# Performance work log

Measured on AMD Instinct MI355X. Metric: run time of the kernel, lower is better.

## Reference

```python
import numpy as np
import jax
import jax.numpy as jnp
from jax import lax


D_MODEL = 1024
BATCH = 8
SEQ = 2048
DEPTH = 2

HEAD_DIM = 64
A_HEADS = D_MODEL // (4 * HEAD_DIM)
IDX_HEADS = 4
IDX_DIM = 64
DSA_TOPK = 256
B_HEADS = D_MODEL // (2 * HEAD_DIM)
B_WIDTH = B_HEADS * HEAD_DIM
DECAY_LORA = 64
AAA_LORA = 64
GATE_LORA = 128
GN_EPS = 64e-5
C_HEADS = D_MODEL // (4 * HEAD_DIM)
CMP_LEN = 32
CMP_STRIDE = 16
CMP_HID = 256
SEL_LEN = 64
SEL_TOPN = 16
WIN = 512
Q_BLOCK = 128
ROPE_THETA = 10000.0
NORM_EPS = 1e-6
NEG = -1e30
MIX_WIDTH = A_HEADS * HEAD_DIM + B_WIDTH + C_HEADS * HEAD_DIM
A_COLS = (A_HEADS * HEAD_DIM, HEAD_DIM, HEAD_DIM, IDX_HEADS * IDX_DIM, IDX_DIM, IDX_HEADS)
B_COLS = (B_WIDTH, B_WIDTH, B_WIDTH, DECAY_LORA, AAA_LORA, GATE_LORA)
C_COLS = (C_HEADS * HEAD_DIM, 6 * HEAD_DIM, 3 * C_HEADS)
IN_COLS = sum(A_COLS) + sum(B_COLS) + sum(C_COLS)
FFN_HIDDEN = ((8 * D_MODEL // 3 + 255) // 256) * 256


def rms_norm(x, g, eps=NORM_EPS):
    xf = x.astype(jnp.float32)
    y = xf * lax.rsqrt(jnp.mean(xf * xf, axis=-1, keepdims=True) + eps)
    return (y * g.astype(jnp.float32)).astype(x.dtype)


def rope(x, pos):
    half = x.shape[-1] // 2
    inv = ROPE_THETA ** (-jnp.arange(half, dtype=jnp.float32) / half)
    ang = pos.astype(jnp.float32)[..., None] * inv
    cos, sin = jnp.cos(ang), jnp.sin(ang)
    xf = x.astype(jnp.float32)
    x1, x2 = xf[..., :half], xf[..., half:]
    return jnp.concatenate([x1 * cos - x2 * sin, x2 * cos + x1 * sin], axis=-1).astype(x.dtype)


def split_cols(z, sizes):
    return jnp.split(z, np.cumsum(sizes)[:-1].tolist(), axis=-1)


def attend(q, k, v, valid):
    s = jnp.einsum('bqhd,bqkd->bqhk', q, k, preferred_element_type=jnp.float32) * HEAD_DIM ** -0.5
    s = jnp.where(valid[:, :, None, :], s, -jnp.inf)
    p = jax.nn.softmax(s, axis=-1).astype(v.dtype)
    return jnp.einsum('bqhk,bqkd->bqhd', p, v)


def dsa_mixer(q, k, v, iq, ik, iw, q_g, k_g):
    B, T = q.shape[:2]
    pos = jnp.arange(T)
    q = rope(rms_norm(q, q_g), pos[:, None])
    k = rope(rms_norm(k, k_g), pos)
    iq = rope(iq, pos[:, None]).astype(jnp.float32)
    ik = rope(ik, pos).astype(jnp.float32)
    iw = iw.astype(jnp.float32)
    topk = min(DSA_TOPK, T // 4)

    def block(i):
        t0 = i * Q_BLOCK
        tq = t0 + jnp.arange(Q_BLOCK)
        qb = lax.dynamic_slice_in_dim(q, t0, Q_BLOCK, axis=1)
        iqb = lax.dynamic_slice_in_dim(iq, t0, Q_BLOCK, axis=1)
        iwb = lax.dynamic_slice_in_dim(iw, t0, Q_BLOCK, axis=1)
        score = jnp.einsum('bqh,bqhs->bqs', iwb,
                           jax.nn.relu(jnp.einsum('bqhd,bsd->bqhs', iqb, ik)))
        score = jnp.where(pos[None, None, :] <= tq[None, :, None], score, -jnp.inf)
        _, idx = lax.top_k(score, topk)
        ks = jax.vmap(lambda kb, ib: kb[ib])(k, idx)
        vs = jax.vmap(lambda vb, ib: vb[ib])(v, idx)
        return attend(qb, ks, vs, idx <= tq[None, :, None])

    o = lax.map(block, jnp.arange(T // Q_BLOCK))
    return jnp.moveaxis(o, 0, 1).reshape(B, T, A_HEADS * HEAD_DIM)


def rwkv7_mixer(zb, mu, w0, w2, a0, a2, g2, k_k, k_a, r_k, ln_w, ln_b):
    B, T, _ = zb.shape
    f32 = jnp.float32
    z_prev = jnp.pad(zb, ((0, 0), (1, 0), (0, 0)))[:, :-1]
    z = zb + (z_prev - zb) * mu
    r, k, v, wd, ad, gd = split_cols(z, B_COLS)
    w_log = -jax.nn.softplus(-(w0 + jnp.tanh(wd) @ w2).astype(f32)) - 0.5
    decay = jnp.exp(-jnp.exp(w_log))
    a = jax.nn.sigmoid((a0 + ad @ a2).astype(f32))
    g = jax.nn.sigmoid(gd) @ g2
    hs = lambda t: t.reshape(B, T, B_HEADS, HEAD_DIM)
    kk = hs((k * k_k).astype(f32))
    kk = kk / jnp.maximum(jnp.linalg.norm(kk, axis=-1, keepdims=True), 1e-12)
    k = hs(k.astype(f32) * (1.0 + (a - 1.0) * k_a))
    r, v, a, decay = hs(r.astype(f32)), hs(v.astype(f32)), hs(a), hs(decay)

    def step(S, inp):
        r_t, w_t, k_t, v_t, kk_t, a_t = inp
        sa = jnp.einsum('bhij,bhj->bhi', S, kk_t)
        S = (S * w_t[:, :, None, :] - sa[..., None] * (kk_t * a_t)[:, :, None, :]
             + v_t[..., None] * k_t[:, :, None, :])
        return S, jnp.einsum('bhij,bhj->bhi', S, r_t)

    xs = tuple(jnp.moveaxis(t, 1, 0) for t in (r, decay, k, v, kk, a))
    S0 = jnp.zeros((B, B_HEADS, HEAD_DIM, HEAD_DIM), f32)
    _, y = lax.scan(step, S0, xs)
    y = jnp.moveaxis(y, 0, 1)
    mean = jnp.mean(y, axis=-1, keepdims=True)
    var = jnp.mean((y - mean) ** 2, axis=-1, keepdims=True)
    y = ((y - mean) * lax.rsqrt(var + GN_EPS)).reshape(B, T, B_WIDTH) * ln_w + ln_b
    bonus = jnp.sum(r * k * r_k, axis=-1, keepdims=True) * v
    y = (y + bonus.reshape(B, T, B_WIDTH)) * g
    return y.astype(zb.dtype)


def nsa_mixer(q, kc, vc, ks, vs, kw, vw, gates, q_g, k_g, pe, w1, w2):
    B, T = q.shape[:2]
    f32 = jnp.float32
    pos = jnp.arange(T)
    scale = HEAD_DIM ** -0.5
    q = rope(rms_norm(q, q_g), pos[:, None])
    n_cmp = (T - CMP_LEN) // CMP_STRIDE + 1
    starts = np.arange(n_cmp) * CMP_STRIDE
    end_pos = starts + CMP_LEN - 1
    blk_idx = starts[:, None] + np.arange(CMP_LEN)[None, :]

    def compress(x, j):
        blk = x[:, blk_idx] + pe[j]
        h = jax.nn.gelu(blk.reshape(B, n_cmp, CMP_LEN * HEAD_DIM) @ w1[j])
        return h @ w2[j]

    k_cmp = rope(rms_norm(compress(kc, 0), k_g), jnp.asarray(end_pos))
    v_cmp = compress(vc, 1)
    s = jnp.einsum('bthd,bnd->bhtn', q, k_cmp, preferred_element_type=f32) * scale
    cmp_valid = jnp.asarray(end_pos)[None, :] <= pos[:, None]
    p = jax.nn.softmax(jnp.where(cmp_valid, s, NEG), axis=-1) * cmp_valid
    o_cmp = jnp.einsum('bhtn,bnd->bthd', p.astype(vc.dtype), v_cmp)
    n_blk = T // SEL_LEN
    sel_start = np.arange(n_blk) * SEL_LEN
    overlap = ((starts[:, None] <= sel_start[None, :] + SEL_LEN - 1)
               & (end_pos[:, None] >= sel_start[None, :])).astype(np.float32)
    imp = jnp.einsum('bhtn,nj->btj', p, jnp.asarray(overlap))
    blk = jnp.arange(n_blk)
    cur = pos // SEL_LEN
    admissible = blk[None, :] * SEL_LEN <= pos[:, None]
    forced = (blk[None, :] == 0) | (blk[None, :] == cur[:, None]) | (blk[None, :] == cur[:, None] - 1)
    imp = jnp.where(admissible, jnp.where(forced, jnp.inf, imp), -jnp.inf)
    top_n = min(SEL_TOPN, n_blk)
    _, sel = lax.top_k(imp, top_n)
    ks = rope(rms_norm(ks, k_g), pos)
    kw = rope(rms_norm(kw, k_g), pos)
    ks_blk = ks.reshape(B, n_blk, SEL_LEN, HEAD_DIM)
    vs_blk = vs.reshape(B, n_blk, SEL_LEN, HEAD_DIM)
    kw_pad = jnp.pad(kw, ((0, 0), (WIN, 0), (0, 0)))
    vw_pad = jnp.pad(vw, ((0, 0), (WIN, 0), (0, 0)))
    in_blk = jnp.arange(SEL_LEN)

    def block(i):
        t0 = i * Q_BLOCK
        tq = t0 + jnp.arange(Q_BLOCK)
        qb = lax.dynamic_slice_in_dim(q, t0, Q_BLOCK, axis=1)
        selb = lax.dynamic_slice_in_dim(sel, t0, Q_BLOCK, axis=1)
        kg = jax.vmap(lambda kb, ib: kb[ib])(ks_blk, selb).reshape(B, Q_BLOCK, top_n * SEL_LEN, HEAD_DIM)
        vg = jax.vmap(lambda vb, ib: vb[ib])(vs_blk, selb).reshape(B, Q_BLOCK, top_n * SEL_LEN, HEAD_DIM)
        kpos = (selb[..., None] * SEL_LEN + in_blk).reshape(B, Q_BLOCK, top_n * SEL_LEN)
        o_slc = attend(qb, kg, vg, kpos <= tq[None, :, None])
        kwb = lax.dynamic_slice_in_dim(kw_pad, t0, WIN + Q_BLOCK, axis=1)
        vwb = lax.dynamic_slice_in_dim(vw_pad, t0, WIN + Q_BLOCK, axis=1)
        wpos = t0 - WIN + jnp.arange(WIN + Q_BLOCK)
        wvalid = ((wpos[None, :] <= tq[:, None]) & (wpos[None, :] > tq[:, None] - WIN)
                  & (wpos[None, :] >= 0))
        sw = jnp.einsum('bqhd,bkd->bqhk', qb, kwb, preferred_element_type=f32) * scale
        sw = jnp.where(wvalid[None, :, None, :], sw, -jnp.inf)
        o_win = jnp.einsum('bqhk,bkd->bqhd', jax.nn.softmax(sw, axis=-1).astype(vwb.dtype), vwb)
        return o_slc, o_win

    o_slc, o_win = lax.map(block, jnp.arange(T // Q_BLOCK))
    unblock = lambda o: jnp.moveaxis(o, 0, 1).reshape(B, T, C_HEADS, HEAD_DIM)
    g = jax.nn.sigmoid(gates.astype(f32)).reshape(B, T, C_HEADS, 3)
    o = g[..., 0:1] * o_cmp + g[..., 1:2] * unblock(o_slc) + g[..., 2:3] * unblock(o_win)
    return o.reshape(B, T, C_HEADS * HEAD_DIM).astype(q.dtype)


def setup_inputs(seed: int = 0) -> dict:
    key = jax.random.key(seed)
    ks = iter(jax.random.split(key, 32))
    nrm = lambda shape, s: jax.random.normal(next(ks), shape, jnp.float32) * s
    L, D = DEPTH, D_MODEL
    return {
        'x': nrm((BATCH, SEQ, D), 1.0),
        'c': nrm((BATCH, D), 1.0),
        'ada_w': nrm((L, D, 6 * D), 0.5 * D ** -0.5),
        'ada_b': nrm((L, 6 * D), 0.01),
        'norm1_g': 1.0 + nrm((L, D), 0.02),
        'w_in': nrm((L, D, IN_COLS), D ** -0.5),
        'dsa_q_g': 1.0 + nrm((L, HEAD_DIM), 0.02),
        'dsa_k_g': 1.0 + nrm((L, HEAD_DIM), 0.02),
        'rwkv_mu': jax.random.uniform(next(ks), (L, sum(B_COLS)), jnp.float32),
        'rwkv_w0': nrm((L, B_WIDTH), 0.5),
        'rwkv_w2': nrm((L, DECAY_LORA, B_WIDTH), DECAY_LORA ** -0.5),
        'rwkv_a0': nrm((L, B_WIDTH), 0.1),
        'rwkv_a2': nrm((L, AAA_LORA, B_WIDTH), AAA_LORA ** -0.5),
        'rwkv_g2': nrm((L, GATE_LORA, B_WIDTH), GATE_LORA ** -0.5),
        'rwkv_k_k': 0.85 + nrm((L, B_WIDTH), 0.05),
        'rwkv_k_a': 1.0 + nrm((L, B_WIDTH), 0.05),
        'rwkv_r_k': nrm((L, B_HEADS, HEAD_DIM), 0.1),
        'rwkv_ln_w': 1.0 + nrm((L, B_WIDTH), 0.02),
        'rwkv_ln_b': nrm((L, B_WIDTH), 0.01),
        'nsa_q_g': 1.0 + nrm((L, HEAD_DIM), 0.02),
        'nsa_k_g': 1.0 + nrm((L, HEAD_DIM), 0.02),
        'nsa_pe': nrm((L, 2, CMP_LEN, HEAD_DIM), 0.02),
        'nsa_w1': nrm((L, 2, CMP_LEN * HEAD_DIM, CMP_HID), (CMP_LEN * HEAD_DIM) ** -0.5),
        'nsa_w2': nrm((L, 2, CMP_HID, HEAD_DIM), CMP_HID ** -0.5),
        'w_out': nrm((L, MIX_WIDTH, D), MIX_WIDTH ** -0.5),
        'norm2_g': 1.0 + nrm((L, D), 0.02),
        'ffn_wi': nrm((L, D, 2 * FFN_HIDDEN), D ** -0.5),
        'ffn_wo': nrm((L, FFN_HIDDEN, D), FFN_HIDDEN ** -0.5),
    }


def reference(x, c, ada_w, ada_b, norm1_g, w_in, dsa_q_g, dsa_k_g, rwkv_mu, rwkv_w0, rwkv_w2,
              rwkv_a0, rwkv_a2, rwkv_g2, rwkv_k_k, rwkv_k_a, rwkv_r_k, rwkv_ln_w, rwkv_ln_b,
              nsa_q_g, nsa_k_g, nsa_pe, nsa_w1, nsa_w2, w_out, norm2_g, ffn_wi, ffn_wo):
    B, T, _ = x.shape
    for l in range(DEPTH):
        mod = jax.nn.silu(c) @ ada_w[l] + ada_b[l]
        sh1, sc1, g1, sh2, sc2, g2 = jnp.split(mod[:, None, :], 6, axis=-1)
        h = rms_norm(x, norm1_g[l]) * (1.0 + sc1) + sh1
        z = h @ w_in[l]
        za, zb, zc = split_cols(z, (sum(A_COLS), sum(B_COLS), sum(C_COLS)))
        qa, ka, va, iq, ik, iw = split_cols(za, A_COLS)
        o_a = dsa_mixer(qa.reshape(B, T, A_HEADS, HEAD_DIM), ka, va,
                        iq.reshape(B, T, IDX_HEADS, IDX_DIM), ik, iw, dsa_q_g[l], dsa_k_g[l])
        o_b = rwkv7_mixer(zb, rwkv_mu[l], rwkv_w0[l], rwkv_w2[l], rwkv_a0[l], rwkv_a2[l], rwkv_g2[l],
                          rwkv_k_k[l], rwkv_k_a[l], rwkv_r_k[l], rwkv_ln_w[l], rwkv_ln_b[l])
        qc, kvc, gc = split_cols(zc, C_COLS)
        kc, vc, ksl, vsl, kwn, vwn = jnp.split(kvc, 6, axis=-1)
        o_c = nsa_mixer(qc.reshape(B, T, C_HEADS, HEAD_DIM), kc, vc, ksl, vsl, kwn, vwn, gc,
                        nsa_q_g[l], nsa_k_g[l], nsa_pe[l], nsa_w1[l], nsa_w2[l])
        mixed = jnp.concatenate([o_a, o_b, o_c], axis=-1) @ w_out[l]
        x = x + g1 * mixed
        h = rms_norm(x, norm2_g[l]) * (1.0 + sc2) + sh2
        gate, up = jnp.split(h @ ffn_wi[l], 2, axis=-1)
        x = x + g2 * ((jax.nn.silu(gate) * up) @ ffn_wo[l])
    return x
```

## Files before the change

kernel.hip:

```cpp
#include <hip/hip_runtime.h>
#include <hip/hip_cooperative_groups.h>
#include <cstdio>
#include <cstdint>
namespace cg = cooperative_groups;

typedef _Float16 h16;
typedef _Float16 half8 __attribute__((ext_vector_type(8)));
typedef _Float16 half4 __attribute__((ext_vector_type(4)));
typedef float f32x4 __attribute__((ext_vector_type(4)));
typedef float f32x16 __attribute__((ext_vector_type(16)));
#define LAS __attribute__((address_space(3)))
#define DI __device__ __forceinline__

constexpr int D = 1024, NB = 8, T = 2048, M = NB * T, FF = 2816, DEPTH = 2;
constexpr int ZC = 3328;
constexpr int C_QA = 0, C_KA = 256, C_VA = 320, C_IQ = 384, C_IK = 640, C_IW = 704;
constexpr int C_R = 768, C_K = 1280, C_V = 1792, C_WD = 2304;
constexpr int C_QC = 2560, C_KC = 2816, C_VC = 2880, C_KS = 2944, C_VS = 3008, C_KW = 3072, C_VW = 3136, C_GC = 3200;
constexpr int NTHREADS = 512;
constexpr int LDS_BYTES = 139264;

constexpr size_t MiB = 1u << 20;
constexpr size_t WS_CTL = 0;
constexpr size_t WS_PTRS = 60 * 1024;
constexpr size_t WS_MOD = 64 * 1024;
constexpr size_t WS_CBIAS = 512 * 1024;
constexpr size_t WS_KCMP = 1 * MiB;
constexpr size_t WS_VCMPT = 1 * MiB + 128 * 1024;
constexpr size_t WS_HID = 2 * MiB;
constexpr size_t WS_KA = 4 * MiB, WS_IK = 6 * MiB, WS_KS = 8 * MiB, WS_KW = 10 * MiB;
constexpr size_t WS_VAT = 12 * MiB, WS_VST = 14 * MiB, WS_VWT = 16 * MiB;
constexpr size_t WS_DMASK = 18 * MiB;
constexpr size_t WS_WIN = 22 * MiB;
constexpr size_t WS_WOUT = WS_WIN + 6656 * 1024;
constexpr size_t WS_WI = WS_WOUT + 2 * MiB;
constexpr size_t WS_WO = WS_WI + 11 * MiB;
constexpr size_t WS_W1 = WS_WO + 5632 * 1024;
constexpr size_t WS_WL = WS_W1 + 2 * MiB;
constexpr size_t WS_ACT = 50 * MiB;
constexpr size_t WS_L16 = WS_ACT, WS_KC = WS_ACT + 8 * MiB, WS_VC = WS_ACT + 12 * MiB;
constexpr size_t WS_DEC = 82 * MiB, WS_A = 98 * MiB, WS_G = 114 * MiB;
constexpr size_t WS_Z = 130 * MiB;
constexpr size_t WS_END = 234 * MiB;
static_assert(WS_WL + 768 * 1024 <= WS_ACT, "weights fit");

struct Params { const float* in[28]; float* out; unsigned char* ws; };
enum { I_X = 0, I_C, I_ADAW, I_ADAB, I_N1G, I_WIN, I_DQG, I_DKG, I_MU, I_W0, I_W2, I_A0, I_A2, I_G2, I_KK, I_KA, I_RK, I_LNW, I_LNB,
       I_NQG, I_NKG, I_PE, I_NW1, I_NW2, I_WOUT, I_N2G, I_FWI, I_FWO };

template <int CTRL> DI float dpp_f(float x) { return __builtin_bit_cast(float, __builtin_amdgcn_update_dpp(0, __builtin_bit_cast(int, x), CTRL, 0xF, 0xF, true)); }
DI float quad_sum(float x) { x += dpp_f<0xB1>(x); x += dpp_f<0x4E>(x); return x; }
DI float red8(float x) { x += dpp_f<0xB1>(x); x += dpp_f<0x4E>(x); x += dpp_f<0x141>(x); return x; }
DI float red16(float x) { x += __shfl_xor(x, 1); x += __shfl_xor(x, 2); x += __shfl_xor(x, 4); x += __shfl_xor(x, 8); return x; }
DI float wave_sum(float x) { for (int o = 1; o < 64; o <<= 1) x += __shfl_xor(x, o); return x; }
DI float sigmoidf_(float x) { return 1.f / (1.f + __expf(-x)); }
DI int crow(int i, int h) { return (i & 3) + 8 * (i >> 2) + 4 * h; }
#define WSYNC() asm volatile("s_waitcnt lgkmcnt(0)" ::: "memory")
#define MFMA32(a, b, c) __builtin_amdgcn_mfma_f32_32x32x16_f16((a), (b), (c), 0, 0, 0)

template <class Tp> DI Tp* launder_ptr(Tp* p) {
    unsigned lo = (unsigned)(uintptr_t)p, hi = (unsigned)((uintptr_t)p >> 32); asm volatile("" : "+v"(lo), "+v"(hi));
    lo = __builtin_amdgcn_readfirstlane(lo); hi = __builtin_amdgcn_readfirstlane(hi); return (Tp*)(((uintptr_t)hi << 32) | lo); }
__shared__ int s_item;
DI int next_item(unsigned* ctr) {
    __syncthreads();
    if (threadIdx.x == 0) s_item = (int)atomicAdd(ctr, 1u);
    __syncthreads();
    return s_item;
}

constexpr int BK = 64, HALF = 128, HT = HALF * BK;
DI void stage_rc(int b, int& R, int& C) { int st = b / 1024, sb = b % 1024, swz = sb ^ (((sb >> 9) & 1) << 5); R = (st >> 1) * 16 + swz / 64; C = (st & 1) * 32 + (swz % 64) / 2; }

template <class Epi>
DI void gemm_unit(const h16* __restrict__ A, int lda, const h16* __restrict__ Bt, int ldb, int K, int brow, int bcol, h16* shm, const Epi& epi) {
#define SA(b, h) (shm + ((b) * 2 + (h)) * HT)
#define SB(b, h) (shm + (4 + (b) * 2 + (h)) * HT)
#define STAGE_A(P, br, kt) do { const h16* _g = A + ((long)(br) * lda + (long)(kt) * BK); \
    __builtin_amdgcn_global_load_lds((const unsigned*)(_g + oa0), (LAS unsigned*)((char*)(P) + tidx * 16), 16, 0, 0); \
    __builtin_amdgcn_global_load_lds((const unsigned*)(_g + oa1), (LAS unsigned*)((char*)(P) + tidx * 16 + 8192), 16, 0, 0); } while (0)
#define STAGE_B(P, br, kt) do { const h16* _g = Bt + ((long)(br) * ldb + (long)(kt) * BK); \
    __builtin_amdgcn_global_load_lds((const unsigned*)(_g + ob0), (LAS unsigned*)((char*)(P) + tidx * 16), 16, 0, 0); \
    __builtin_amdgcn_global_load_lds((const unsigned*)(_g + ob1), (LAS unsigned*)((char*)(P) + tidx * 16 + 8192), 16, 0, 0); } while (0)
#define LDA(dst, b, h) _Pragma("unroll") for (int m = 0; m < 4; ++m) _Pragma("unroll") for (int k = 0; k < 2; ++k) dst[m][k] = *reinterpret_cast<const half8*>((char*)SA(b, h) + la + (m * 2 + k) * 1024)
#define LDB(dst, b, h) _Pragma("unroll") for (int n = 0; n < 2; ++n) _Pragma("unroll") for (int k = 0; k < 2; ++k) dst[n][k] = *reinterpret_cast<const half8*>((char*)SB(b, h) + lb + (n * 2 + k) * 1024)
#define MMA(ai, bj, At_, Bt_) do { __builtin_amdgcn_s_setprio(1); \
    _Pragma("unroll") for (int m = 0; m < 4; ++m) _Pragma("unroll") for (int n = 0; n < 2; ++n) _Pragma("unroll") for (int k = 0; k < 2; ++k) \
        acc[ai][bj][m][n] = __builtin_amdgcn_mfma_f32_16x16x32_f16(Bt_[n][k], At_[m][k], acc[ai][bj][m][n], 0, 0, 0); \
    __builtin_amdgcn_s_setprio(0); } while (0)
#define WAIT_V(n) asm volatile("s_waitcnt vmcnt(" #n ")" ::: "memory")
#define WAIT_L(n) asm volatile("s_waitcnt lgkmcnt(" #n ")" ::: "memory")
#define BAR __builtin_amdgcn_s_barrier()
#define SCHED __builtin_amdgcn_sched_barrier(0)
    int tidx = threadIdx.x; asm volatile("" : "+v"(tidx));
    const int wid = tidx >> 6, lane = tidx & 63, wr = wid >> 2, wc = wid & 3, fr = lane & 15, fq = lane >> 4;
    const int lpart = ((fr * 64 + fq * 16) ^ ((fr >> 3) << 5));
    const int la = wr * 8192 + lpart, lb = wc * 4096 + lpart;
    int oa0, oa1, ob0, ob1;
    { int _r, _c; stage_rc(tidx * 16, _r, _c); oa0 = _r * lda + _c; ob0 = _r * ldb + _c; stage_rc(tidx * 16 + 8192, _r, _c); oa1 = _r * lda + _c; ob1 = _r * ldb + _c; }
    f32x4 acc[2][2][4][2] = {};
    half8 At[4][2], B0[2][2], B1[2][2];
    const int nt = K / BK;
    STAGE_B(SB(0, 0), bcol, 0); STAGE_A(SA(0, 0), brow, 0);
    STAGE_B(SB(0, 1), bcol + HALF, 0); STAGE_A(SA(0, 1), brow + HALF, 0);
    if (wr == 1) BAR;
    WAIT_V(4); BAR;
    STAGE_B(SB(1, 0), bcol, 1); STAGE_A(SA(1, 0), brow, 1); STAGE_B(SB(1, 1), bcol + HALF, 1);
    WAIT_V(6); BAR;
    for (int t = 0; t < nt - 2; t += 2) {
        LDB(B0, 0, 0); SCHED; LDA(At, 0, 0); STAGE_A(SA(1, 1), brow + HALF, t + 1);
        WAIT_L(8); BAR; WAIT_L(0); MMA(0, 0, At, B0); BAR; SCHED;
        LDB(B1, 0, 1); STAGE_B(SB(0, 0), bcol, t + 2);
        BAR; WAIT_L(0); MMA(0, 1, At, B1); BAR;
        LDA(At, 0, 1); STAGE_A(SA(0, 0), brow, t + 2);
        BAR; WAIT_L(0); MMA(1, 0, At, B0); BAR; SCHED;
        STAGE_B(SB(0, 1), bcol + HALF, t + 2);
        WAIT_V(6); BAR; MMA(1, 1, At, B1); BAR;
        LDB(B0, 1, 0); SCHED; LDA(At, 1, 0); STAGE_A(SA(0, 1), brow + HALF, t + 2);
        WAIT_L(8); BAR; WAIT_L(0); MMA(0, 0, At, B0); BAR; SCHED;
        LDB(B1, 1, 1); STAGE_B(SB(1, 0), bcol, t + 3);
        BAR; WAIT_L(0); MMA(0, 1, At, B1); BAR;
        LDA(At, 1, 1); STAGE_A(SA(1, 0), brow, t + 3);
        BAR; WAIT_L(0); MMA(1, 0, At, B0); BAR; SCHED;
        STAGE_B(SB(1, 1), bcol + HALF, t + 3);
        WAIT_V(6); BAR; MMA(1, 1, At, B1); BAR;
    }
    { LDB(B0, 0, 0); LDA(At, 0, 0); STAGE_A(SA(1, 1), brow + HALF, nt - 1);
      BAR; WAIT_L(0); MMA(0, 0, At, B0); BAR;
      LDB(B1, 0, 1); BAR; WAIT_L(0); MMA(0, 1, At, B1); BAR;
      LDA(At, 0, 1); WAIT_V(4); BAR; WAIT_L(0); MMA(1, 0, At, B0); MMA(1, 1, At, B1); BAR; }
    { LDB(B0, 1, 0); LDA(At, 1, 0); WAIT_V(2); BAR; WAIT_L(0); MMA(0, 0, At, B0); BAR;
      LDB(B1, 1, 1); WAIT_V(0); BAR; WAIT_L(0); MMA(0, 1, At, B1); BAR;
      LDA(At, 1, 1); BAR; WAIT_L(0); MMA(1, 0, At, B0); MMA(1, 1, At, B1); BAR; }
    if (wr == 0) BAR;
    epi(acc, brow + wr * 64 + fr, bcol + wc * 32 + fq * 4);
    __syncthreads();
}
DI bool unit_order(int L, int nM, int nN, int& pm, int& pn) {
    const int nwg = nM * nN; if (L >= nwg) return false;
    int wgid = L; { const int q = nwg / 8, r = nwg % 8, xcd = wgid % 8, off = wgid / 8; wgid = (xcd < r ? xcd * (q + 1) : r * (q + 1) + (xcd - r) * q) + off; }
    const int nig = 8 * nN, gid = wgid / nig, fm = gid * 8, gsz = (nM - fm) < 8 ? (nM - fm) : 8;
    pm = fm + ((wgid % nig) % gsz); pn = (wgid % nig) / gsz; return true;
}
typedef f32x4 Acc[2][2][4][2];
#define EPI_LOOP _Pragma("unroll") for (int ai = 0; ai < 2; ++ai) _Pragma("unroll") for (int bj = 0; bj < 2; ++bj) _Pragma("unroll") for (int m = 0; m < 4; ++m) _Pragma("unroll") for (int n = 0; n < 2; ++n)
struct EpiZ { h16* z; int ld;
    DI void operator()(Acc& acc, int r0, int c0) const { EPI_LOOP { const int row = r0 + ai * 128 + m * 16, col = c0 + bj * 128 + n * 16;
        half4 v; _Pragma("unroll") for (int j = 0; j < 4; ++j) v[j] = (h16)acc[ai][bj][m][n][j]; *(half4*)(z + (size_t)row * ld + col) = v; } } };
struct EpiLora { h16 *dec, *a, *g; const float *w0, *a0;
    DI void operator()(Acc& acc, int r0, int c0) const { EPI_LOOP { const int row = r0 + ai * 128 + m * 16, col = c0 + bj * 128 + n * 16; half4 v;
        if (col < 512) { _Pragma("unroll") for (int j = 0; j < 4; ++j) { const float lw = w0[col + j] + acc[ai][bj][m][n][j]; v[j] = (h16)__expf(-0.60653066f * sigmoidf_(lw)); } *(half4*)(dec + (size_t)row * 512 + col) = v; }
        else if (col < 1024) { _Pragma("unroll") for (int j = 0; j < 4; ++j) v[j] = (h16)sigmoidf_(a0[col - 512 + j] + acc[ai][bj][m][n][j]); *(half4*)(a + (size_t)row * 512 + col - 512) = v; }
        else { _Pragma("unroll") for (int j = 0; j < 4; ++j) v[j] = (h16)acc[ai][bj][m][n][j]; *(half4*)(g + (size_t)row * 512 + col - 1024) = v; } } } };
struct EpiCmp { h16* hid; const float* bias;
    DI void operator()(Acc& acc, int r0, int c0) const { EPI_LOOP { const int row = r0 + ai * 128 + m * 16, col = c0 + bj * 128 + n * 16; half4 v;
        _Pragma("unroll") for (int j = 0; j < 4; ++j) { const float x = acc[ai][bj][m][n][j] + bias[col + j]; const float u = 0.7978845608f * (x + 0.044715f * x * x * x);
            const float th = 1.f - 2.f / (1.f + __expf(2.f * u)); v[j] = (h16)(0.5f * x * (1.f + th)); }
        *(half4*)(hid + (size_t)row * 256 + col) = v; } } };
struct EpiRes { const float* xin; float* xout; const float* gate;
    DI void operator()(Acc& acc, int r0, int c0) const { EPI_LOOP { const int row = r0 + ai * 128 + m * 16, col = c0 + bj * 128 + n * 16;
        const f32x4 xi = *(const f32x4*)(xin + (size_t)row * D + col); const f32x4 gg = *(const f32x4*)(gate + (size_t)(row >> 11) * 6144 + col);
        f32x4 o; _Pragma("unroll") for (int j = 0; j < 4; ++j) o[j] = xi[j] + gg[j] * acc[ai][bj][m][n][j]; *(f32x4*)(xout + (size_t)row * D + col) = o; } } };
struct EpiSwiglu { h16* hid;
    DI void operator()(Acc& acc, int r0, int c0) const { _Pragma("unroll") for (int ai = 0; ai < 2; ++ai) _Pragma("unroll") for (int m = 0; m < 4; ++m) _Pragma("unroll") for (int n = 0; n < 2; ++n) {
        const int row = r0 + ai * 128 + m * 16; const int tcol = c0 & 255, pn = c0 >> 8; const int col = pn * 128 + tcol + n * 16; half4 v;
        _Pragma("unroll") for (int j = 0; j < 4; ++j) { const float gt = acc[ai][0][m][n][j], up = acc[ai][1][m][n][j]; v[j] = (h16)(gt * sigmoidf_(gt) * up); }
        *(half4*)(hid + (size_t)row * FF + col) = v; } } };

struct Ctx {
    float* out; unsigned char* ws; char* lds; unsigned* ctl;
    int tid, lane, wave, gw, ngw;
    template <class Tp> DI Tp* W(size_t off) const { return (Tp*)(ws + off); }
    DI const float* inp(int i) const { return ((const float* const*)(ws + WS_PTRS))[i]; }
    DI const float* inl(int i, int l, size_t per_layer) const { return inp(i) + (size_t)l * per_layer; }
};

template <class CM>
DI void tr_item(const float* __restrict__ Wsrc, int K, int Nsrc, h16* WT, int k0, int n0, float* scr, int lane, CM cm) {
    const int sc = cm(n0 + (lane & 31));
#pragma unroll 8
    for (int i = 0; i < 32; ++i) { const int kk = 2 * i + (lane >> 5); scr[kk * 33 + (lane & 31)] = sc >= 0 ? Wsrc[(size_t)(k0 + kk) * Nsrc + sc] : 0.f; }
    WSYNC();
    const int c = lane & 7;
#pragma unroll
    for (int j = 0; j < 4; ++j) { const int n = (lane >> 3) + 8 * j; const float* s = scr + (8 * c) * 33 + n; half8 o;
        _Pragma("unroll") for (int q = 0; q < 8; ++q) o[q] = (h16)s[q * 33];
        *(half8*)(WT + (size_t)(n0 + n) * K + k0 + 8 * c) = o; }
    WSYNC();
}
DI void convert_weights(const Ctx& c, int l) {
    float* scr = (float*)(c.lds + c.wave * 8448);
    constexpr int I_IN = 16 * 104, I_OUT = 16 * 32, I_FI = 16 * 176, I_FO = 44 * 32, I_W1 = 32 * 8;
    constexpr int NIT = I_IN + I_OUT + I_FI + I_FO + 2 * I_W1;
    for (int it = c.gw; it < NIT; it += c.ngw) {
        int r = it;
        if (r < I_IN) { tr_item(c.inl(I_WIN, l, (size_t)D * 3152), D, 3152, c.W<h16>(WS_WIN), (r / 104) * 64, (r % 104) * 32, scr, c.lane,
                                [](int n) { return n < 708 ? n : (n < 768 ? -1 : (n < 3212 ? n - 60 : -1)); }); continue; } r -= I_IN;
        if (r < I_OUT) { tr_item(c.inl(I_WOUT, l, (size_t)D * D), D, D, c.W<h16>(WS_WOUT), (r / 32) * 64, (r % 32) * 32, scr, c.lane, [](int n) { return n; }); continue; } r -= I_OUT;
        if (r < I_FI) { tr_item(c.inl(I_FWI, l, (size_t)D * 2 * FF), D, 2 * FF, c.W<h16>(WS_WI), (r / 176) * 64, (r % 176) * 32, scr, c.lane,
                                [](int n) { const int pn = n >> 8, q = n & 255; return q < 128 ? pn * 128 + q : FF + pn * 128 + (q - 128); }); continue; } r -= I_FI;
        if (r < I_FO) { tr_item(c.inl(I_FWO, l, (size_t)FF * D), FF, D, c.W<h16>(WS_WO), (r / 32) * 64, (r % 32) * 32, scr, c.lane, [](int n) { return n; }); continue; } r -= I_FO;
        const int j = r / I_W1; r %= I_W1;
        tr_item(c.inl(I_NW1, l, (size_t)2 * 2048 * 256) + (size_t)j * 2048 * 256, 2048, 256, c.W<h16>(WS_W1) + (size_t)j * 256 * 2048, (r / 8) * 64, (r % 8) * 32, scr, c.lane, [](int n) { return n; });
    }
    const float* w2 = c.inl(I_W2, l, 64 * 512); const float* a2 = c.inl(I_A2, l, 64 * 512); const float* g2 = c.inl(I_G2, l, 128 * 512);
    h16* wl = c.W<h16>(WS_WL);
    for (int e = blockIdx.x * NTHREADS + c.tid; e < 1536 * 256; e += gridDim.x * NTHREADS) {
        const int n = e >> 8, k = e & 255; float v = 0.f;
        if (n < 512) { if (k < 64) v = w2[k * 512 + n]; }
        else if (n < 1024) { if (k >= 64 && k < 128) v = a2[(k - 64) * 512 + n - 512]; }
        else { if (k >= 128) v = g2[(k - 128) * 512 + n - 1024]; }
        wl[e] = (h16)v;
    }
}
template <int NV>
DI void gemv_item(const Ctx& c, const float* aL, int K, const float* __restrict__ Wsrc, int N, int n0, const float* bias, float* out, int out_stride, float* red) {
    const int nl = c.tid & 31, kc = c.tid >> 5, kper = K / 16;
    float acc[NV]; for (int v = 0; v < NV; ++v) acc[v] = 0.f;
    for (int k = kc * kper; k < (kc + 1) * kper; ++k) { const float w = Wsrc[(size_t)k * N + n0 + nl]; for (int v = 0; v < NV; ++v) acc[v] += aL[v * K + k] * w; }
    for (int v = 0; v < NV; ++v) red[(kc * NV + v) * 32 + nl] = acc[v];
    __syncthreads();
    if (c.tid < 32 * NV) { const int v = c.tid >> 5; float s = bias ? bias[n0 + nl] : 0.f; _Pragma("unroll") for (int q = 0; q < 16; ++q) s += red[(q * NV + v) * 32 + nl]; out[(size_t)v * out_stride + n0 + nl] = s; }
    __syncthreads();
}
DI void phase_mod(const Ctx& c) {
    float* sil = (float*)(c.lds + 70000); float* red = (float*)(c.lds + 70000 + 32768);
    for (int e = c.tid; e < 8 * 1024; e += NTHREADS) { const float x = c.inp(I_C)[e]; sil[e] = x * sigmoidf_(x); }
    __syncthreads();
    for (int it = blockIdx.x; it < 2 * 192; it += gridDim.x) { const int l = it / 192, n0 = (it % 192) * 32;
        gemv_item<8>(c, sil, 1024, c.inl(I_ADAW, l, (size_t)1024 * 6144), 6144, n0, c.inl(I_ADAB, l, 6144), c.W<float>(WS_MOD) + (size_t)l * 8 * 6144, 6144, red); }
}
DI void phase_cbias(const Ctx& c, int l) {
    float* pe = (float*)(c.lds + 70000); float* red = (float*)(c.lds + 70000 + 32768);
    __syncthreads();
    for (int e = c.tid; e < 2 * 2048; e += NTHREADS) pe[e] = c.inl(I_PE, l, 2 * 2048)[e];
    __syncthreads();
    for (int it = (int)gridDim.x - 1 - (int)blockIdx.x; it < 16; it += gridDim.x) { const int j = it >> 3, n0 = (it & 7) * 32;
        gemv_item<1>(c, pe + j * 2048, 2048, c.inl(I_NW1, l, (size_t)2 * 2048 * 256) + (size_t)j * 2048 * 256, 256, n0, nullptr, c.W<float>(WS_CBIAS) + j * 256, 256, red); }
}
DI void phase_norm(const Ctx& c, const float* x, const float* g, const float* mod_l, int sh_off, int sc_off) {
    h16* act = c.W<h16>(WS_ACT);
    for (int m = c.gw; m < M; m += c.ngw) {
        const f32x4* xr = (const f32x4*)(x + (size_t)m * D) + c.lane; f32x4 v[4]; float s = 0.f;
        _Pragma("unroll") for (int j = 0; j < 4; ++j) { v[j] = xr[64 * j]; s += v[j].x * v[j].x + v[j].y * v[j].y + v[j].z * v[j].z + v[j].w * v[j].w; }
        const float rstd = 1.f / sqrtf(wave_sum(s) * (1.f / D) + 1e-6f);
        const float* mb = mod_l + (size_t)(m >> 11) * 6144;
        _Pragma("unroll") for (int j = 0; j < 4; ++j) { const int col = 4 * c.lane + 256 * j; const f32x4 gg = *(const f32x4*)(g + col), sc = *(const f32x4*)(mb + sc_off + col), sh = *(const f32x4*)(mb + sh_off + col);
            half4 o; _Pragma("unroll") for (int q = 0; q < 4; ++q) o[q] = (h16)(v[j][q] * rstd * gg[q] * (1.f + sc[q]) + sh[q]);
            *(half4*)(act + (size_t)m * D + col) = o; }
    }
}
template <class Epi>
DI void phase_gemm(const Ctx& c, const h16* A, int lda, const h16* Bt, int ldb, int K, int nM, int nN, const Epi& epi) {
    for (int i = 0;; ++i) { int pm, pn; if (!unit_order(i * (int)gridDim.x + (int)blockIdx.x, nM, nN, pm, pn)) break;
        gemm_unit(A, lda, Bt, ldb, K, pm * 256, pn * 256, (h16*)c.lds, epi); }
}

DI void phase_prep(const Ctx& c, int l) {
    h16* Z = c.W<h16>(WS_Z);
    const float* dqg = c.inl(I_DQG, l, 64); const float* dkg = c.inl(I_DKG, l, 64); const float* nqg = c.inl(I_NQG, l, 64); const float* nkg = c.inl(I_NKG, l, 64);
    const float* mu = c.inl(I_MU, l, 1792);
    const int lane = c.lane; const bool hi = lane >= 32;
    const float inv = powf(10000.f, -(float)(lane & 31) * (1.f / 32.f));
    const float g_dq = dqg[lane], g_dk = dkg[lane], g_nq = nqg[lane], g_nk = nkg[lane];
    for (int m = c.gw; m < M; m += c.ngw) {
        const int b = m >> 11, t = m & 2047; h16* zr = Z + (size_t)m * ZC;
        const float ang = (float)t * inv; const float cs = cosf(ang), sn = sinf(ang);
        auto rope = [&](float x) { const float o = __shfl_xor(x, 32); return hi ? x * cs + o * sn : x * cs - o * sn; };
        auto normrope = [&](float x, float g) { const float ss = wave_sum(x * x); return rope(x * (1.f / sqrtf(ss * (1.f / 64.f) + 1e-6f)) * g); };
        _Pragma("unroll") for (int h = 0; h < 4; ++h) { h16* p = zr + C_QA + h * 64 + lane; *p = (h16)(normrope((float)*p, g_dq) * 0.125f); }
        c.W<h16>(WS_KA)[(size_t)m * 64 + lane] = (h16)normrope((float)zr[C_KA + lane], g_dk);
        c.W<h16>(WS_VAT)[((size_t)b * 64 + lane) * T + t] = zr[C_VA + lane];
        _Pragma("unroll") for (int h = 0; h < 4; ++h) { h16* p = zr + C_IQ + h * 64 + lane; *p = (h16)rope((float)*p); }
        c.W<h16>(WS_IK)[(size_t)m * 64 + lane] = (h16)rope((float)zr[C_IK + lane]);
        _Pragma("unroll") for (int h = 0; h < 4; ++h) { h16* p = zr + C_QC + h * 64 + lane; *p = (h16)(normrope((float)*p, g_nq) * 0.125f); }
        c.W<h16>(WS_KC)[(size_t)m * 64 + lane] = zr[C_KC + lane];
        c.W<h16>(WS_VC)[(size_t)m * 64 + lane] = zr[C_VC + lane];
        c.W<h16>(WS_KS)[(size_t)m * 64 + lane] = (h16)normrope((float)zr[C_KS + lane], g_nk);
        c.W<h16>(WS_VST)[((size_t)b * 64 + lane) * T + t] = zr[C_VS + lane];
        c.W<h16>(WS_KW)[(size_t)m * 64 + lane] = (h16)normrope((float)zr[C_KW + lane], g_nk);
        c.W<h16>(WS_VWT)[((size_t)b * 64 + lane) * T + t] = zr[C_VW + lane];
        { const int c4 = lane * 4; const half4 zc = *(const half4*)(zr + C_WD + c4); half4 zp = {0, 0, 0, 0}; if (t > 0) zp = *(const half4*)(zr - ZC + C_WD + c4);
          half4 o; _Pragma("unroll") for (int q = 0; q < 4; ++q) { const float a = (float)zc[q], v = a + ((float)zp[q] - a) * mu[1536 + c4 + q];
              o[q] = (h16)(c4 < 64 ? tanhf(v) : (c4 < 128 ? v : sigmoidf_(v))); }
          *(half4*)(c.W<h16>(WS_L16) + (size_t)m * 256 + c4) = o; }
    }
}

constexpr int SCS = 2056;
DI unsigned sortable(float v) { if (v == 0.f) v = 0.f; const unsigned u = __builtin_bit_cast(unsigned, v); return (u & 0x80000000u) ? ~u : (u | 0x80000000u); }
DI void dsa_select_item(const Ctx& c, int item) {
    const int b = item >> 7, t0 = (item & 127) * 16; const int lane = c.lane, w = c.wave;
    unsigned* dmask = c.W<unsigned>(WS_DMASK);
    if (t0 < 256) {
        for (int e = c.tid; e < 16 * 64; e += NTHREADS) { const int qi = e >> 6, wd = e & 63, t = t0 + qi; const int nb = t + 1 - 32 * wd;
            dmask[(size_t)(b * T + t) * 64 + wd] = nb <= 0 ? 0u : (nb >= 32 ? 0xFFFFFFFFu : ((1u << nb) - 1u)); }
        return;
    }
    float* sc = (float*)c.lds;
    const h16* Z = c.W<h16>(WS_Z); const h16* IK = c.W<h16>(WS_IK) + (size_t)b * T * 64;
    const int r = lane & 31, hf = lane >> 5, hd = r & 3;
    half8 qf[2][4]; float iw[2];
    _Pragma("unroll") for (int cb = 0; cb < 2; ++cb) { const int mq = b * T + t0 + 8 * cb + (r >> 2); const h16* zq = Z + (size_t)mq * ZC;
        _Pragma("unroll") for (int ks = 0; ks < 4; ++ks) qf[cb][ks] = *(const half8*)(zq + C_IQ + hd * 64 + 16 * ks + 8 * hf);
        iw[cb] = (float)zq[C_IW + hd]; }
    const int ntile = (t0 + 15) / 32 + 1;
    for (int kt = w; kt < ntile; kt += 8) {
        const h16* kr = IK + (size_t)(32 * kt + r) * 64 + 8 * hf;
        f32x16 s0 = {}, s1 = {};
        _Pragma("unroll") for (int ks = 0; ks < 4; ++ks) { const half8 kf = *(const half8*)(kr + 16 * ks); s0 = MFMA32(kf, qf[0][ks], s0); s1 = MFMA32(kf, qf[1][ks], s1); }
        _Pragma("unroll") for (int i = 0; i < 16; ++i) { const int key = 32 * kt + crow(i, hf);
            const float v0 = quad_sum(iw[0] * fmaxf(s0[i], 0.f)), v1 = quad_sum(iw[1] * fmaxf(s1[i], 0.f));
            if (hd == 0) { sc[(r >> 2) * SCS + key] = v0; sc[(8 + (r >> 2)) * SCS + key] = v1; } }
    }
    __syncthreads();
    _Pragma("unroll") for (int qq = 0; qq < 2; ++qq) {
        const int qi = 2 * w + qq, t = t0 + qi; unsigned u[32];
        _Pragma("unroll") for (int i = 0; i < 32; ++i) { const int key = 64 * i + lane; u[i] = key <= t ? sortable(sc[qi * SCS + key]) : 0u; }
        unsigned thr = 0u; bool exact = false;
        for (int bit = 31; bit >= 0; --bit) { const unsigned cand = thr | (1u << bit); int cnt = 0;
            _Pragma("unroll") for (int i = 0; i < 32; ++i) cnt += (u[i] >= cand) ? 1 : 0;
            for (int o = 1; o < 64; o <<= 1) cnt += __shfl_xor(cnt, o);
            if (cnt >= 256) { thr = cand; if (cnt == 256) { exact = true; break; } } }
        int need = 0;
        if (!exact) { int cg_ = 0; _Pragma("unroll") for (int i = 0; i < 32; ++i) cg_ += (u[i] > thr) ? 1 : 0; for (int o = 1; o < 64; o <<= 1) cg_ += __shfl_xor(cg_, o); need = 256 - cg_; }
        unsigned long long mine = 0ull; int run = 0;
        _Pragma("unroll") for (int i = 0; i < 32; ++i) { bool sel;
            if (exact) sel = u[i] >= thr;
            else { const bool eq = (u[i] == thr); const unsigned long long be = __ballot(eq); const int pre = run + __popcll(be & ((1ull << lane) - 1ull)); sel = (u[i] > thr) || (eq && pre < need); run += __popcll(be); }
            const unsigned long long bs = __ballot(sel); if (lane == i) mine = bs; }
        if (lane < 32) *(unsigned long long*)(dmask + (size_t)(b * T + t) * 64 + 2 * lane) = mine;
    }
}

struct Flash { f32x16 o0, o1; float mx, l; DI void init() { _Pragma("unroll") for (int i = 0; i < 16; ++i) { o0[i] = 0.f; o1[i] = 0.f; } mx = -1e30f; l = 0.f; } };
template <class VF>
DI void flash_tile(Flash& f, const half8 (&qf)[4], const h16* Kb, const h16* Vt, int ldv, int key0, int lane, VF valid) {
    const int r = lane & 31, hf = lane >> 5;
    const h16* kr = Kb + (size_t)(key0 + r) * 64 + 8 * hf;
    f32x16 s = {};
    _Pragma("unroll") for (int ks = 0; ks < 4; ++ks) { const half8 kf = *(const half8*)(kr + 16 * ks); s = MFMA32(kf, qf[ks], s); }
    float tmax = -1e30f;
    _Pragma("unroll") for (int i = 0; i < 16; ++i) { s[i] = valid(i) ? s[i] : -1e30f; tmax = fmaxf(tmax, s[i]); }
    tmax = fmaxf(tmax, __shfl_xor(tmax, 32));
    const float mnew = fmaxf(f.mx, tmax), alpha = __expf(f.mx - mnew);
    float psum = 0.f;
    _Pragma("unroll") for (int i = 0; i < 16; ++i) { const float p = s[i] > -1e29f ? __expf(s[i] - mnew) : 0.f; s[i] = p; psum += p; }
    f.l = f.l * alpha + psum; f.mx = mnew;
    _Pragma("unroll") for (int i = 0; i < 16; ++i) { f.o0[i] *= alpha; f.o1[i] *= alpha; }
    _Pragma("unroll") for (int st = 0; st < 2; ++st) { half8 pf; _Pragma("unroll") for (int j = 0; j < 8; ++j) pf[j] = (h16)s[8 * st + j];
        const h16* vp0 = Vt + (size_t)r * ldv + key0 + 16 * st + 4 * hf; const h16* vp1 = vp0 + (size_t)32 * ldv;
        const half4 a0 = *(const half4*)vp0, b0 = *(const half4*)(vp0 + 8), a1 = *(const half4*)vp1, b1 = *(const half4*)(vp1 + 8);
        const half8 v0 = __builtin_shufflevector(a0, b0, 0, 1, 2, 3, 4, 5, 6, 7), v1 = __builtin_shufflevector(a1, b1, 0, 1, 2, 3, 4, 5, 6, 7);
        f.o0 = MFMA32(v0, pf, f.o0); f.o1 = MFMA32(v1, pf, f.o1); }
}
DI void store_o(h16* dst  , const f32x16& o0, const f32x16& o1, int hf) {
    _Pragma("unroll") for (int g = 0; g < 4; ++g) { half4 a, b; _Pragma("unroll") for (int j = 0; j < 4; ++j) { a[j] = (h16)o0[4 * g + j]; b[j] = (h16)o1[4 * g + j]; }
        *(half4*)(dst + 8 * g + 4 * hf) = a; *(half4*)(dst + 32 + 8 * g + 4 * hf) = b; }
}
DI void dsa_attn_wave(const Ctx& c, int b, int t0) {
    const int lane = c.lane, r = lane & 31, hf = lane >> 5, hd = r & 3, t = t0 + (r >> 2), m = b * T + t;
    const h16* zq = c.W<h16>(WS_Z) + (size_t)m * ZC + C_QA + hd * 64 + 8 * hf;
    half8 qf[4]; _Pragma("unroll") for (int ks = 0; ks < 4; ++ks) qf[ks] = *(const half8*)(zq + 16 * ks);
    const h16* Kb = c.W<h16>(WS_KA) + (size_t)b * T * 64; const h16* Vt = c.W<h16>(WS_VAT) + (size_t)b * 64 * T;
    const unsigned* mrow = c.W<unsigned>(WS_DMASK) + (size_t)m * 64;
    Flash f; f.init();
    const int ntile = (t0 + 7) / 32 + 1;
    for (int kt = 0; kt < ntile; ++kt) { const unsigned word = mrow[kt]; if (__ballot(word != 0u) == 0ull) continue;
        flash_tile(f, qf, Kb, Vt, T, 32 * kt, lane, [&](int i) { return ((word >> crow(i, hf)) & 1u) != 0u; }); }
    const float lt = f.l + __shfl_xor(f.l, 32), inv = 1.f / lt;
    _Pragma("unroll") for (int i = 0; i < 16; ++i) { f.o0[i] *= inv; f.o1[i] *= inv; }
    store_o(c.W<h16>(WS_ACT) + (size_t)m * D + hd * 64, f.o0, f.o1, hf);
}
DI void nsa_attn_wave(const Ctx& c, int b, int t0) {
    const int lane = c.lane, w = c.wave, r = lane & 31, hf = lane >> 5, hd = r & 3, qi = r >> 2, t = t0 + qi, m = b * T + t;
    const h16* zrow = c.W<h16>(WS_Z) + (size_t)m * ZC;
    half8 qf[4]; _Pragma("unroll") for (int ks = 0; ks < 4; ++ks) qf[ks] = *(const half8*)(zrow + C_QC + hd * 64 + 8 * hf + 16 * ks);
    const float g0 = sigmoidf_((float)zrow[C_GC + hd * 3 + 0]), g1 = sigmoidf_((float)zrow[C_GC + hd * 3 + 1]), g2 = sigmoidf_((float)zrow[C_GC + hd * 3 + 2]);
    float* GS = (float*)(c.lds + w * 4096); float* LA = GS + 256; float* IMPF = GS + 512; unsigned* SELM = (unsigned*)(GS + 768);
    f32x16 a0, a1;
    {
        const h16* Kc = c.W<h16>(WS_KCMP) + (size_t)b * 128 * 64; const h16* Vc = c.W<h16>(WS_VCMPT) + (size_t)b * 64 * 128;
        const int nmax = t >= 31 ? ((t - 31) >> 4) : -1;
        f32x16 s[4]; float mxv = -1e30f;
        _Pragma("unroll") for (int tl = 0; tl < 4; ++tl) { const h16* kr = Kc + (size_t)(32 * tl + r) * 64 + 8 * hf; f32x16 a = {};
            _Pragma("unroll") for (int ks = 0; ks < 4; ++ks) { const half8 kf = *(const half8*)(kr + 16 * ks); a = MFMA32(kf, qf[ks], a); }
            _Pragma("unroll") for (int i = 0; i < 16; ++i) { const int n = 32 * tl + crow(i, hf); a[i] = n <= nmax ? a[i] : -1e30f; mxv = fmaxf(mxv, a[i]); }
            s[tl] = a; }
        mxv = fmaxf(mxv, __shfl_xor(mxv, 32));
        float sum = 0.f;
        _Pragma("unroll") for (int tl = 0; tl < 4; ++tl) _Pragma("unroll") for (int i = 0; i < 16; ++i) { const float p = s[tl][i] > -1e29f ? __expf(s[tl][i] - mxv) : 0.f; s[tl][i] = p; sum += p; }
        sum += __shfl_xor(sum, 32);
        const float inv = sum > 0.f ? 1.f / sum : 0.f;
        f32x16 o0 = {}, o1 = {};
        _Pragma("unroll") for (int tl = 0; tl < 4; ++tl) { _Pragma("unroll") for (int i = 0; i < 16; ++i) s[tl][i] *= inv;
            _Pragma("unroll") for (int st = 0; st < 2; ++st) { half8 pf; _Pragma("unroll") for (int j = 0; j < 8; ++j) pf[j] = (h16)s[tl][8 * st + j];
                const h16* vp0 = Vc + (size_t)r * 128 + 32 * tl + 16 * st + 4 * hf; const h16* vp1 = vp0 + 32 * 128;
                const half4 x0 = *(const half4*)vp0, y0 = *(const half4*)(vp0 + 8), x1 = *(const half4*)vp1, y1 = *(const half4*)(vp1 + 8);
                o0 = MFMA32(__builtin_shufflevector(x0, y0, 0, 1, 2, 3, 4, 5, 6, 7), pf, o0); o1 = MFMA32(__builtin_shufflevector(x1, y1, 0, 1, 2, 3, 4, 5, 6, 7), pf, o1); } }
        _Pragma("unroll") for (int i = 0; i < 16; ++i) { a0[i] = g0 * o0[i]; a1[i] = g0 * o1[i]; }
        _Pragma("unroll") for (int tl = 0; tl < 4; ++tl) _Pragma("unroll") for (int g = 0; g < 4; ++g) { const int G = 8 * tl + 2 * g + hf;
            const float gs = quad_sum((s[tl][4 * g] + s[tl][4 * g + 1]) + (s[tl][4 * g + 2] + s[tl][4 * g + 3])); const float la = quad_sum(s[tl][4 * g + 3]);
            if (hd == 0) { GS[qi * 32 + G] = gs; LA[qi * 32 + G] = la; } }
        WSYNC();
        _Pragma("unroll") for (int it = 0; it < 4; ++it) { const int q = (lane >> 5) + 2 * it, j = lane & 31, tq = t0 + q, cur = tq >> 6;
            const float imp = GS[q * 32 + j] + (j > 0 ? LA[q * 32 + j - 1] : 0.f);
            const bool adm = (j * 64 <= tq), forced = (j == 0) || (j == cur) || (j == cur - 1);
            IMPF[q * 32 + j] = adm ? (forced ? __builtin_inff() : imp) : -__builtin_inff(); }
        WSYNC();
        _Pragma("unroll") for (int it = 0; it < 4; ++it) { const int q = (lane >> 5) + 2 * it, j = lane & 31; const float mv = IMPF[q * 32 + j]; int rank = 0;
            _Pragma("unroll") for (int jj = 0; jj < 32; ++jj) { const float ov = IMPF[q * 32 + jj]; rank += (ov > mv || (ov == mv && jj < j)) ? 1 : 0; }
            const unsigned long long bs = __ballot(rank < 16);
            if (lane == 0) { SELM[2 * it] = (unsigned)bs; SELM[2 * it + 1] = (unsigned)(bs >> 32); } }
        WSYNC();
    }
    const unsigned selmask = SELM[qi];
    WSYNC();
    {
        const h16* Kb = c.W<h16>(WS_KS) + (size_t)b * T * 64; const h16* Vt = c.W<h16>(WS_VST) + (size_t)b * 64 * T;
        Flash f; f.init();
        const int ntile = (t0 + 7) / 32 + 1;
        for (int kt = 0; kt < ntile; ++kt) { const bool bit = ((selmask >> (kt >> 1)) & 1u) != 0u; if (__ballot(bit) == 0ull) continue;
            const int key0 = 32 * kt; flash_tile(f, qf, Kb, Vt, T, key0, lane, [&](int i) { return bit && (key0 + crow(i, hf) <= t); }); }
        const float lt = f.l + __shfl_xor(f.l, 32), sc = g1 / lt;
        _Pragma("unroll") for (int i = 0; i < 16; ++i) { a0[i] += sc * f.o0[i]; a1[i] += sc * f.o1[i]; }
    }
    {
        const h16* Kb = c.W<h16>(WS_KW) + (size_t)b * T * 64; const h16* Vt = c.W<h16>(WS_VWT) + (size_t)b * 64 * T;
        Flash f; f.init();
        const int lo = (t0 - 511 > 0 ? t0 - 511 : 0) >> 5, hiT = (t0 + 7) >> 5;
        for (int kt = lo; kt <= hiT; ++kt) { const int key0 = 32 * kt;
            flash_tile(f, qf, Kb, Vt, T, key0, lane, [&](int i) { const int key = key0 + crow(i, hf); return key <= t && key > t - 512; }); }
        const float lt = f.l + __shfl_xor(f.l, 32), sc = g2 / lt;
        _Pragma("unroll") for (int i = 0; i < 16; ++i) { a0[i] += sc * f.o0[i]; a1[i] += sc * f.o1[i]; }
    }
    store_o(c.W<h16>(WS_ACT) + (size_t)m * D + 768 + hd * 64, a0, a1, hf);
}

DI void rwkv_item(const Ctx& c, int l, int item) {
    const int b = item >> 3, h = item & 7; const int tid = c.tid, lane = c.lane, w = c.wave;
    float* kkL = (float*)c.lds; float* wL = kkL + 2048; float* kpL = wL + 2048; float* bbL = kpL + 2048; float* rrL = bbL + 2048; float* vvL = rrL + 2048; float* yL = vvL + 2048;
    const h16* Z = c.W<h16>(WS_Z); const h16* DEC = c.W<h16>(WS_DEC); const h16* AA = c.W<h16>(WS_A); const h16* GG = c.W<h16>(WS_G); h16* MIX = c.W<h16>(WS_ACT);
    const float* mu = c.inl(I_MU, l, 1792); const float* k_k = c.inl(I_KK, l, 512); const float* k_a = c.inl(I_KA, l, 512); const float* r_k = c.inl(I_RK, l, 512);
    const float* ln_w = c.inl(I_LNW, l, 512); const float* ln_b = c.inl(I_LNB, l, 512);
    const int s_ = tid >> 4, ch = (tid & 15) * 4, col = h * 64 + ch;
    float mur[4], muk[4], muv[4], kkc[4], kac[4], rkc[4], lw[4], lb[4];
    _Pragma("unroll") for (int q = 0; q < 4; ++q) { mur[q] = mu[col + q]; muk[q] = mu[512 + col + q]; muv[q] = mu[1024 + col + q]; kkc[q] = k_k[col + q]; kac[q] = k_a[col + q]; rkc[q] = r_k[col + q]; lw[q] = ln_w[col + q]; lb[q] = ln_b[col + q]; }
    const int rl = lane >> 3, cc = lane & 7, irow = 8 * w + rl, j0 = 8 * cc;
    float S[8]; _Pragma("unroll") for (int q = 0; q < 8; ++q) S[q] = 0.f;
    for (int chunk = 0; chunk < 64; ++chunk) {
        const int tt0 = chunk * 32; const int m = b * T + tt0 + s_;
        __syncthreads();
        {
            const h16* zr = Z + (size_t)m * ZC; const bool hasp = (tt0 + s_) > 0;
            const half4 r4 = *(const half4*)(zr + C_R + col), k4 = *(const half4*)(zr + C_K + col), v4 = *(const half4*)(zr + C_V + col);
            half4 rp = {0, 0, 0, 0}, kp_ = {0, 0, 0, 0}, vp = {0, 0, 0, 0};
            if (hasp) { rp = *(const half4*)(zr - ZC + C_R + col); kp_ = *(const half4*)(zr - ZC + C_K + col); vp = *(const half4*)(zr - ZC + C_V + col); }
            const half4 d4 = *(const half4*)(DEC + (size_t)m * 512 + col), a4 = *(const half4*)(AA + (size_t)m * 512 + col);
            float rr[4], kx[4], vv[4], kr[4]; float ss = 0.f;
            _Pragma("unroll") for (int q = 0; q < 4; ++q) { const float r0 = (float)r4[q], k0 = (float)k4[q], v0 = (float)v4[q];
                rr[q] = r0 + ((float)rp[q] - r0) * mur[q]; kx[q] = k0 + ((float)kp_[q] - k0) * muk[q]; vv[q] = v0 + ((float)vp[q] - v0) * muv[q];
                kr[q] = kx[q] * kkc[q]; ss += kr[q] * kr[q]; }
            ss = red16(ss); const float inrm = 1.f / fmaxf(sqrtf(ss), 1e-12f);
            f32x4 o_kk, o_w, o_kp, o_bb, o_r, o_v;
            _Pragma("unroll") for (int q = 0; q < 4; ++q) { const float a = (float)a4[q]; const float kk = kr[q] * inrm;
                o_kk[q] = kk; o_w[q] = (float)d4[q]; o_kp[q] = kx[q] * (1.f + (a - 1.f) * kac[q]); o_bb[q] = kk * a; o_r[q] = rr[q]; o_v[q] = vv[q]; }
            *(f32x4*)(kkL + s_ * 64 + ch) = o_kk; *(f32x4*)(wL + s_ * 64 + ch) = o_w; *(f32x4*)(kpL + s_ * 64 + ch) = o_kp;
            *(f32x4*)(bbL + s_ * 64 + ch) = o_bb; *(f32x4*)(rrL + s_ * 64 + ch) = o_r; *(f32x4*)(vvL + s_ * 64 + ch) = o_v;
        }
        __syncthreads();
#pragma unroll 4
        for (int s = 0; s < 32; ++s) {
            const f32x4 ka = *(const f32x4*)(kkL + s * 64 + j0), kb = *(const f32x4*)(kkL + s * 64 + j0 + 4);
            const f32x4 wa = *(const f32x4*)(wL + s * 64 + j0), wb = *(const f32x4*)(wL + s * 64 + j0 + 4);
            const f32x4 pa = *(const f32x4*)(kpL + s * 64 + j0), pb = *(const f32x4*)(kpL + s * 64 + j0 + 4);
            const f32x4 ba = *(const f32x4*)(bbL + s * 64 + j0), bb = *(const f32x4*)(bbL + s * 64 + j0 + 4);
            const f32x4 ra = *(const f32x4*)(rrL + s * 64 + j0), rb = *(const f32x4*)(rrL + s * 64 + j0 + 4);
            const float vv = vvL[s * 64 + irow];
            float sa = 0.f, sb = 0.f;
            _Pragma("unroll") for (int q = 0; q < 4; ++q) { sa += S[q] * ka[q]; sb += S[4 + q] * kb[q]; }
            sa = red8(sa + sb);
            float ya = 0.f, yb = 0.f;
            _Pragma("unroll") for (int q = 0; q < 4; ++q) { S[q] = S[q] * wa[q] + (vv * pa[q] - sa * ba[q]); S[4 + q] = S[4 + q] * wb[q] + (vv * pb[q] - sa * bb[q]); ya += S[q] * ra[q]; yb += S[4 + q] * rb[q]; }
            const float y = red8(ya + yb);
            if (cc == 0) yL[s * 64 + irow] = y;
        }
        __syncthreads();
        {
            const f32x4 y4 = *(const f32x4*)(yL + s_ * 64 + ch); const f32x4 r4 = *(const f32x4*)(rrL + s_ * 64 + ch), p4 = *(const f32x4*)(kpL + s_ * 64 + ch), v4 = *(const f32x4*)(vvL + s_ * 64 + ch);
            const float mean = red16((y4[0] + y4[1]) + (y4[2] + y4[3])) * (1.f / 64.f);
            float vs = 0.f, bs = 0.f; _Pragma("unroll") for (int q = 0; q < 4; ++q) { const float d = y4[q] - mean; vs += d * d; bs += r4[q] * p4[q] * rkc[q]; }
            const float rstd = 1.f / sqrtf(red16(vs) * (1.f / 64.f) + 64e-5f); bs = red16(bs);
            const half4 g4 = *(const half4*)(GG + (size_t)m * 512 + col); half4 o;
            _Pragma("unroll") for (int q = 0; q < 4; ++q) o[q] = (h16)((((y4[q] - mean) * rstd * lw[q] + lb[q]) + bs * v4[q]) * (float)g4[q]);
            *(half4*)(MIX + (size_t)m * D + 256 + col) = o;
        }
    }
}

DI void phase_cmp2(const Ctx& c, int l) {
    const h16* HID = c.W<h16>(WS_HID); const float* w2 = c.inl(I_NW2, l, 2 * 256 * 64); const float* nkg = c.inl(I_NKG, l, 64);
    const int lane = c.lane; const bool hi = lane >= 32; const float inv = powf(10000.f, -(float)(lane & 31) * (1.f / 32.f));
    for (int it = c.gw; it < 2 * 1024; it += c.ngw) { const int j = it >> 10, rrow = it & 1023, b = rrow >> 7, n = rrow & 127;
        float acc = 0.f;
        if (n < 127) { const h16* hr = HID + ((size_t)j * 1024 + rrow) * 256; const float* wj = w2 + (size_t)j * 256 * 64;
            for (int k = 0; k < 256; k += 8) { const half8 hv = *(const half8*)(hr + k); _Pragma("unroll") for (int q = 0; q < 8; ++q) acc += (float)hv[q] * wj[(k + q) * 64 + lane]; } }
        if (j == 0) { const float ss = wave_sum(acc * acc); float y = acc * (1.f / sqrtf(ss * (1.f / 64.f) + 1e-6f)) * nkg[lane];
            const float ang = (float)(16 * n + 31) * inv; const float cs = cosf(ang), sn = sinf(ang); const float o = __shfl_xor(y, 32); y = hi ? y * cs + o * sn : y * cs - o * sn;
            c.W<h16>(WS_KCMP)[((size_t)b * 128 + n) * 64 + lane] = (h16)(n < 127 ? y : 0.f); }
        else c.W<h16>(WS_VCMPT)[((size_t)b * 64 + lane) * 128 + n] = (h16)acc; }
}

__global__ void __launch_bounds__(NTHREADS) fwd_kernel(Params p) {
    extern __shared__ __attribute__((aligned(16))) char lds[];
    cg::grid_group grid = cg::this_grid();
    Ctx c; c.out = p.out; c.ws = p.ws; c.lds = lds; c.ctl = (unsigned*)(p.ws + WS_CTL);
    if (threadIdx.x < 28) ((const float**)(p.ws + WS_PTRS))[threadIdx.x] = p.in[threadIdx.x];
    __threadfence(); __syncthreads();
    c.tid = threadIdx.x; c.lane = c.tid & 63; c.wave = __builtin_amdgcn_readfirstlane(c.tid >> 6); c.gw = blockIdx.x * 8 + c.wave; c.ngw = gridDim.x * 8;
    h16* ACT = c.W<h16>(WS_ACT); h16* Z = c.W<h16>(WS_Z);

#define PH() do { c.ws = launder_ptr(c.ws); c.out = launder_ptr(c.out); asm volatile("" : "+v"(c.tid)); c.lane = c.tid & 63; c.wave = __builtin_amdgcn_readfirstlane(c.tid >> 6); c.gw = blockIdx.x * 8 + c.wave; } while (0)
    phase_mod(c);
#pragma unroll 1
    for (int l = 0; l < DEPTH; ++l) {
        const float* mod_l = c.W<float>(WS_MOD) + (size_t)l * 8 * 6144;
        const float* xin = l == 0 ? c.inp(I_X) : c.out;
        PH(); convert_weights(c, l);
        PH(); phase_cbias(c, l);
        if (l == 0) grid.sync();
        PH();
        phase_norm(c, xin, c.inl(I_N1G, l, D), mod_l, 0, 1024);
        grid.sync(); PH();
        phase_gemm(c, ACT, D, c.W<h16>(WS_WIN), D, D, 64, 13, EpiZ{Z, ZC});
        grid.sync(); PH();
        phase_prep(c, l);
        grid.sync(); PH();
        {
            unsigned* ctr = c.ctl + 16 * (2 * l);
            for (;;) { const int it = next_item(ctr); if (it >= 8 + 384 + 1024) break; PH();
                if (it < 8) { const int j = it >> 2, pm = it & 3;
                    gemm_unit(c.W<h16>(j ? WS_VC : WS_KC), 1024, c.W<h16>(WS_W1) + (size_t)j * 256 * 2048, 2048, 2048, pm * 256, 0, (h16*)lds, EpiCmp{c.W<h16>(WS_HID) + (size_t)j * 1024 * 256, c.W<float>(WS_CBIAS) + j * 256}); }
                else if (it < 392) { const int u = it - 8, pm = u / 6, pn = u % 6;
                    gemm_unit(c.W<h16>(WS_L16), 256, c.W<h16>(WS_WL), 256, 256, pm * 256, pn * 256, (h16*)lds, EpiLora{c.W<h16>(WS_DEC), c.W<h16>(WS_A), c.W<h16>(WS_G), c.inl(I_W0, l, 512), c.inl(I_A0, l, 512)}); }
                else dsa_select_item(c, 1023 - (it - 392)); }
        }
        grid.sync(); PH();
        phase_cmp2(c, l);
        grid.sync(); PH();
        {
            unsigned* ctr = c.ctl + 16 * (2 * l + 1);
            for (;;) { const int it = next_item(ctr); if (it >= 64 + 512) break; PH();
                if (it < 64) rwkv_item(c, l, it);
                else { const int a = it - 64; const int kind = a >> 8, idx = 255 - (a & 255); const int b = idx & 7, qb = idx >> 3; const int t0 = qb * 64 + c.wave * 8;
                    if (kind == 0) nsa_attn_wave(c, b, t0); else dsa_attn_wave(c, b, t0); } }
        }
        grid.sync(); PH();
        phase_gemm(c, ACT, D, c.W<h16>(WS_WOUT), D, D, 64, 4, EpiRes{xin, c.out, mod_l + 2048});
        grid.sync(); PH();
        phase_norm(c, c.out, c.inl(I_N2G, l, D), mod_l, 3072, 4096);
        grid.sync(); PH();
        phase_gemm(c, ACT, D, c.W<h16>(WS_WI), D, D, 64, 22, EpiSwiglu{Z});
        grid.sync(); PH();
        phase_gemm(c, Z, FF, c.W<h16>(WS_WO), FF, FF, 64, 4, EpiRes{c.out, c.out, mod_l + 5120});
        grid.sync(); PH();
    }
}

extern "C" void kernel_launch(void* const* d_in, const int* in_sizes, int n_in, void* d_out, int out_size, void* d_ws, size_t ws_size, hipStream_t stream) {
    static int grid_blocks = 0;
    if (grid_blocks == 0) {
        if (n_in != 28 || ws_size < WS_END) { fprintf(stderr, "kernel_launch: unexpected n_in %d / ws %zu\n", n_in, ws_size); grid_blocks = -1; return; }
        int dev = 0, cus = 0, per_cu = 0;
        hipGetDevice(&dev); hipDeviceGetAttribute(&cus, hipDeviceAttributeMultiprocessorCount, dev);
        hipFuncSetAttribute((const void*)fwd_kernel, hipFuncAttributeMaxDynamicSharedMemorySize, LDS_BYTES);
        hipOccupancyMaxActiveBlocksPerMultiprocessor(&per_cu, (const void*)fwd_kernel, NTHREADS, LDS_BYTES);
        if (per_cu < 1) { fprintf(stderr, "kernel_launch: occupancy query says %d blocks/CU\n", per_cu); per_cu = 1; }
        grid_blocks = cus * 1;
    }
    if (grid_blocks < 0) return;
    hipMemsetAsync((char*)d_ws + WS_CTL, 0, 64 * 1024, stream);
    Params p{};
    for (int i = 0; i < 28; ++i) p.in[i] = (const float*)d_in[i];
    p.out = (float*)d_out; p.ws = (unsigned char*)d_ws;
    void* args[] = {&p};
    hipError_t e = hipLaunchCooperativeKernel((const void*)fwd_kernel, dim3(grid_blocks), dim3(NTHREADS), args, LDS_BYTES, stream);
    if (e != hipSuccess) fprintf(stderr, "cooperative launch failed: %s (grid %d)\n", hipGetErrorString(e), grid_blocks);
}
```

Measured before the change: 3.752 ms.

## Use fast rcp/rsq intrinsics, ballot-popcount counting, and scalarized addressing

```diff
diff --git a/kernel.hip b/kernel.hip
--- a/kernel.hip
+++ b/kernel.hip
@@ -53,7 +53,9 @@
 DI float red8(float x) { x += dpp_f<0xB1>(x); x += dpp_f<0x4E>(x); x += dpp_f<0x141>(x); return x; }
 DI float red16(float x) { x += __shfl_xor(x, 1); x += __shfl_xor(x, 2); x += __shfl_xor(x, 4); x += __shfl_xor(x, 8); return x; }
 DI float wave_sum(float x) { for (int o = 1; o < 64; o <<= 1) x += __shfl_xor(x, o); return x; }
-DI float sigmoidf_(float x) { return 1.f / (1.f + __expf(-x)); }
+DI float rcpf_(float x) { return __builtin_amdgcn_rcpf(x); }
+DI float rsqf_(float x) { return __builtin_amdgcn_rsqf(x); }
+DI float sigmoidf_(float x) { return rcpf_(1.f + __expf(-x)); }
 DI int crow(int i, int h) { return (i & 3) + 8 * (i >> 2) + 4 * h; }
 #define WSYNC() asm volatile("s_waitcnt lgkmcnt(0)" ::: "memory")
 #define MFMA32(a, b, c) __builtin_amdgcn_mfma_f32_32x32x16_f16((a), (b), (c), 0, 0, 0)
@@ -61,10 +63,11 @@
 template <class Tp> DI Tp* launder_ptr(Tp* p) {
     unsigned lo = (unsigned)(uintptr_t)p, hi = (unsigned)((uintptr_t)p >> 32); asm volatile("" : "+v"(lo), "+v"(hi));
     lo = __builtin_amdgcn_readfirstlane(lo); hi = __builtin_amdgcn_readfirstlane(hi); return (Tp*)(((uintptr_t)hi << 32) | lo); }
+DI int lane_id() { return (int)__builtin_amdgcn_mbcnt_hi(~0u, __builtin_amdgcn_mbcnt_lo(~0u, 0u)); }
 __shared__ int s_item;
-DI int next_item(unsigned* ctr) {
-    __syncthreads();
-    if (threadIdx.x == 0) s_item = (int)atomicAdd(ctr, 1u);
+DI int next_item(unsigned* ctr, int tid) {
+    __syncthreads();
+    if (tid == 0) s_item = (int)atomicAdd(ctr, 1u);
     __syncthreads();
     return s_item;
 }
@@ -73,15 +76,15 @@
 DI void stage_rc(int b, int& R, int& C) { int st = b / 1024, sb = b % 1024, swz = sb ^ (((sb >> 9) & 1) << 5); R = (st >> 1) * 16 + swz / 64; C = (st & 1) * 32 + (swz % 64) / 2; }
 
 template <class Epi>
-DI void gemm_unit(const h16* __restrict__ A, int lda, const h16* __restrict__ Bt, int ldb, int K, int brow, int bcol, h16* shm, const Epi& epi) {
+DI void gemm_unit(int tid_in, const h16* __restrict__ A, int lda, const h16* __restrict__ Bt, int ldb, int K, int brow, int bcol, h16* shm, const Epi& epi) {
 #define SA(b, h) (shm + ((b) * 2 + (h)) * HT)
 #define SB(b, h) (shm + (4 + (b) * 2 + (h)) * HT)
-#define STAGE_A(P, br, kt) do { const h16* _g = A + ((long)(br) * lda + (long)(kt) * BK); \
+#define STAGE_A(P, br, kt) do { const char* _g = (const char*)(A + ((long)(br) * lda + (long)(kt) * BK)); \
     __builtin_amdgcn_global_load_lds((const unsigned*)(_g + oa0), (LAS unsigned*)((char*)(P) + tidx * 16), 16, 0, 0); \
-    __builtin_amdgcn_global_load_lds((const unsigned*)(_g + oa1), (LAS unsigned*)((char*)(P) + tidx * 16 + 8192), 16, 0, 0); } while (0)
-#define STAGE_B(P, br, kt) do { const h16* _g = Bt + ((long)(br) * ldb + (long)(kt) * BK); \
+    __builtin_amdgcn_global_load_lds((const unsigned*)(_g + (size_t)lda * 128 + oa0), (LAS unsigned*)((char*)(P) + tidx * 16 + 8192), 16, 0, 0); } while (0)
+#define STAGE_B(P, br, kt) do { const char* _g = (const char*)(Bt + ((long)(br) * ldb + (long)(kt) * BK)); \
     __builtin_amdgcn_global_load_lds((const unsigned*)(_g + ob0), (LAS unsigned*)((char*)(P) + tidx * 16), 16, 0, 0); \
-    __builtin_amdgcn_global_load_lds((const unsigned*)(_g + ob1), (LAS unsigned*)((char*)(P) + tidx * 16 + 8192), 16, 0, 0); } while (0)
+    __builtin_amdgcn_global_load_lds((const unsigned*)(_g + (size_t)ldb * 128 + ob0), (LAS unsigned*)((char*)(P) + tidx * 16 + 8192), 16, 0, 0); } while (0)
 #define LDA(dst, b, h) _Pragma("unroll") for (int m = 0; m < 4; ++m) _Pragma("unroll") for (int k = 0; k < 2; ++k) dst[m][k] = *reinterpret_cast<const half8*>((char*)SA(b, h) + la + (m * 2 + k) * 1024)
 #define LDB(dst, b, h) _Pragma("unroll") for (int n = 0; n < 2; ++n) _Pragma("unroll") for (int k = 0; k < 2; ++k) dst[n][k] = *reinterpret_cast<const half8*>((char*)SB(b, h) + lb + (n * 2 + k) * 1024)
 #define MMA(ai, bj, At_, Bt_) do { __builtin_amdgcn_s_setprio(1); \
@@ -92,12 +95,12 @@
 #define WAIT_L(n) asm volatile("s_waitcnt lgkmcnt(" #n ")" ::: "memory")
 #define BAR __builtin_amdgcn_s_barrier()
 #define SCHED __builtin_amdgcn_sched_barrier(0)
-    int tidx = threadIdx.x; asm volatile("" : "+v"(tidx));
+    int tidx = tid_in; asm volatile("" : "+v"(tidx));
     const int wid = tidx >> 6, lane = tidx & 63, wr = wid >> 2, wc = wid & 3, fr = lane & 15, fq = lane >> 4;
     const int lpart = ((fr * 64 + fq * 16) ^ ((fr >> 3) << 5));
     const int la = wr * 8192 + lpart, lb = wc * 4096 + lpart;
-    int oa0, oa1, ob0, ob1;
-    { int _r, _c; stage_rc(tidx * 16, _r, _c); oa0 = _r * lda + _c; ob0 = _r * ldb + _c; stage_rc(tidx * 16 + 8192, _r, _c); oa1 = _r * lda + _c; ob1 = _r * ldb + _c; }
+    unsigned oa0, ob0;
+    { int _r, _c; stage_rc(tidx * 16, _r, _c); oa0 = (unsigned)(_r * lda + _c) * 2u; ob0 = (unsigned)(_r * ldb + _c) * 2u; }
     f32x4 acc[2][2][4][2] = {};
     half8 At[4][2], B0[2][2], B1[2][2];
     const int nt = K / BK;
@@ -155,7 +158,7 @@
 struct EpiCmp { h16* hid; const float* bias;
     DI void operator()(Acc& acc, int r0, int c0) const { EPI_LOOP { const int row = r0 + ai * 128 + m * 16, col = c0 + bj * 128 + n * 16; half4 v;
         _Pragma("unroll") for (int j = 0; j < 4; ++j) { const float x = acc[ai][bj][m][n][j] + bias[col + j]; const float u = 0.7978845608f * (x + 0.044715f * x * x * x);
-            const float th = 1.f - 2.f / (1.f + __expf(2.f * u)); v[j] = (h16)(0.5f * x * (1.f + th)); }
+            const float th = 1.f - 2.f * rcpf_(1.f + __expf(2.f * u)); v[j] = (h16)(0.5f * x * (1.f + th)); }
         *(half4*)(hid + (size_t)row * 256 + col) = v; } } };
 struct EpiRes { const float* xin; float* xout; const float* gate;
     DI void operator()(Acc& acc, int r0, int c0) const { EPI_LOOP { const int row = r0 + ai * 128 + m * 16, col = c0 + bj * 128 + n * 16;
@@ -171,7 +174,8 @@
     float* out; unsigned char* ws; char* lds; unsigned* ctl;
     int tid, lane, wave, gw, ngw;
     template <class Tp> DI Tp* W(size_t off) const { return (Tp*)(ws + off); }
-    DI const float* inp(int i) const { return ((const float* const*)(ws + WS_PTRS))[i]; }
+    DI const float* inp(int i) const { const unsigned* t = (const unsigned*)(ws + WS_PTRS) + 2 * i;
+        const unsigned lo = __builtin_amdgcn_readfirstlane(t[0]), hi = __builtin_amdgcn_readfirstlane(t[1]); return (const float*)(((uintptr_t)hi << 32) | lo); }
     DI const float* inl(int i, int l, size_t per_layer) const { return inp(i) + (size_t)l * per_layer; }
 };
 
@@ -243,7 +247,7 @@
     for (int m = c.gw; m < M; m += c.ngw) {
         const f32x4* xr = (const f32x4*)(x + (size_t)m * D) + c.lane; f32x4 v[4]; float s = 0.f;
         _Pragma("unroll") for (int j = 0; j < 4; ++j) { v[j] = xr[64 * j]; s += v[j].x * v[j].x + v[j].y * v[j].y + v[j].z * v[j].z + v[j].w * v[j].w; }
-        const float rstd = 1.f / sqrtf(wave_sum(s) * (1.f / D) + 1e-6f);
+        const float rstd = rsqf_(wave_sum(s) * (1.f / D) + 1e-6f);
         const float* mb = mod_l + (size_t)(m >> 11) * 6144;
         _Pragma("unroll") for (int j = 0; j < 4; ++j) { const int col = 4 * c.lane + 256 * j; const f32x4 gg = *(const f32x4*)(g + col), sc = *(const f32x4*)(mb + sc_off + col), sh = *(const f32x4*)(mb + sh_off + col);
             half4 o; _Pragma("unroll") for (int q = 0; q < 4; ++q) o[q] = (h16)(v[j][q] * rstd * gg[q] * (1.f + sc[q]) + sh[q]);
@@ -253,7 +257,7 @@
 template <class Epi>
 DI void phase_gemm(const Ctx& c, const h16* A, int lda, const h16* Bt, int ldb, int K, int nM, int nN, const Epi& epi) {
     for (int i = 0;; ++i) { int pm, pn; if (!unit_order(i * (int)gridDim.x + (int)blockIdx.x, nM, nN, pm, pn)) break;
-        gemm_unit(A, lda, Bt, ldb, K, pm * 256, pn * 256, (h16*)c.lds, epi); }
+        gemm_unit(c.tid, A, lda, Bt, ldb, K, pm * 256, pn * 256, (h16*)c.lds, epi); }
 }
 
 DI void phase_prep(const Ctx& c, int l) {
@@ -267,7 +271,7 @@
         const int b = m >> 11, t = m & 2047; h16* zr = Z + (size_t)m * ZC;
         const float ang = (float)t * inv; const float cs = cosf(ang), sn = sinf(ang);
         auto rope = [&](float x) { const float o = __shfl_xor(x, 32); return hi ? x * cs + o * sn : x * cs - o * sn; };
-        auto normrope = [&](float x, float g) { const float ss = wave_sum(x * x); return rope(x * (1.f / sqrtf(ss * (1.f / 64.f) + 1e-6f)) * g); };
+        auto normrope = [&](float x, float g) { const float ss = wave_sum(x * x); return rope(x * rsqf_(ss * (1.f / 64.f) + 1e-6f) * g); };
         _Pragma("unroll") for (int h = 0; h < 4; ++h) { h16* p = zr + C_QA + h * 64 + lane; *p = (h16)(normrope((float)*p, g_dq) * 0.125f); }
         c.W<h16>(WS_KA)[(size_t)m * 64 + lane] = (h16)normrope((float)zr[C_KA + lane], g_dk);
         c.W<h16>(WS_VAT)[((size_t)b * 64 + lane) * T + t] = zr[C_VA + lane];
@@ -319,11 +323,10 @@
         _Pragma("unroll") for (int i = 0; i < 32; ++i) { const int key = 64 * i + lane; u[i] = key <= t ? sortable(sc[qi * SCS + key]) : 0u; }
         unsigned thr = 0u; bool exact = false;
         for (int bit = 31; bit >= 0; --bit) { const unsigned cand = thr | (1u << bit); int cnt = 0;
-            _Pragma("unroll") for (int i = 0; i < 32; ++i) cnt += (u[i] >= cand) ? 1 : 0;
-            for (int o = 1; o < 64; o <<= 1) cnt += __shfl_xor(cnt, o);
+            _Pragma("unroll") for (int i = 0; i < 32; ++i) cnt += __popcll(__ballot(u[i] >= cand));
             if (cnt >= 256) { thr = cand; if (cnt == 256) { exact = true; break; } } }
         int need = 0;
-        if (!exact) { int cg_ = 0; _Pragma("unroll") for (int i = 0; i < 32; ++i) cg_ += (u[i] > thr) ? 1 : 0; for (int o = 1; o < 64; o <<= 1) cg_ += __shfl_xor(cg_, o); need = 256 - cg_; }
+        if (!exact) { int cg_ = 0; _Pragma("unroll") for (int i = 0; i < 32; ++i) cg_ += __popcll(__ballot(u[i] > thr)); need = 256 - cg_; }
         unsigned long long mine = 0ull; int run = 0;
         _Pragma("unroll") for (int i = 0; i < 32; ++i) { bool sel;
             if (exact) sel = u[i] >= thr;
@@ -368,7 +371,7 @@
     const int ntile = (t0 + 7) / 32 + 1;
     for (int kt = 0; kt < ntile; ++kt) { const unsigned word = mrow[kt]; if (__ballot(word != 0u) == 0ull) continue;
         flash_tile(f, qf, Kb, Vt, T, 32 * kt, lane, [&](int i) { return ((word >> crow(i, hf)) & 1u) != 0u; }); }
-    const float lt = f.l + __shfl_xor(f.l, 32), inv = 1.f / lt;
+    const float lt = f.l + __shfl_xor(f.l, 32), inv = rcpf_(lt);
     _Pragma("unroll") for (int i = 0; i < 16; ++i) { f.o0[i] *= inv; f.o1[i] *= inv; }
     store_o(c.W<h16>(WS_ACT) + (size_t)m * D + hd * 64, f.o0, f.o1, hf);
 }
@@ -391,7 +394,7 @@
         float sum = 0.f;
         _Pragma("unroll") for (int tl = 0; tl < 4; ++tl) _Pragma("unroll") for (int i = 0; i < 16; ++i) { const float p = s[tl][i] > -1e29f ? __expf(s[tl][i] - mxv) : 0.f; s[tl][i] = p; sum += p; }
         sum += __shfl_xor(sum, 32);
-        const float inv = sum > 0.f ? 1.f / sum : 0.f;
+        const float inv = sum > 0.f ? rcpf_(sum) : 0.f;
         f32x16 o0 = {}, o1 = {};
         _Pragma("unroll") for (int tl = 0; tl < 4; ++tl) { _Pragma("unroll") for (int i = 0; i < 16; ++i) s[tl][i] *= inv;
             _Pragma("unroll") for (int st = 0; st < 2; ++st) { half8 pf; _Pragma("unroll") for (int j = 0; j < 8; ++j) pf[j] = (h16)s[tl][8 * st + j];
@@ -422,7 +425,7 @@
         const int ntile = (t0 + 7) / 32 + 1;
         for (int kt = 0; kt < ntile; ++kt) { const bool bit = ((selmask >> (kt >> 1)) & 1u) != 0u; if (__ballot(bit) == 0ull) continue;
             const int key0 = 32 * kt; flash_tile(f, qf, Kb, Vt, T, key0, lane, [&](int i) { return bit && (key0 + crow(i, hf) <= t); }); }
-        const float lt = f.l + __shfl_xor(f.l, 32), sc = g1 / lt;
+        const float lt = f.l + __shfl_xor(f.l, 32), sc = g1 * rcpf_(lt);
         _Pragma("unroll") for (int i = 0; i < 16; ++i) { a0[i] += sc * f.o0[i]; a1[i] += sc * f.o1[i]; }
     }
     {
@@ -431,7 +434,7 @@
         const int lo = (t0 - 511 > 0 ? t0 - 511 : 0) >> 5, hiT = (t0 + 7) >> 5;
         for (int kt = lo; kt <= hiT; ++kt) { const int key0 = 32 * kt;
             flash_tile(f, qf, Kb, Vt, T, key0, lane, [&](int i) { const int key = key0 + crow(i, hf); return key <= t && key > t - 512; }); }
-        const float lt = f.l + __shfl_xor(f.l, 32), sc = g2 / lt;
+        const float lt = f.l + __shfl_xor(f.l, 32), sc = g2 * rcpf_(lt);
         _Pragma("unroll") for (int i = 0; i < 16; ++i) { a0[i] += sc * f.o0[i]; a1[i] += sc * f.o1[i]; }
     }
     store_o(c.W<h16>(WS_ACT) + (size_t)m * D + 768 + hd * 64, a0, a1, hf);
@@ -461,7 +464,7 @@
             _Pragma("unroll") for (int q = 0; q < 4; ++q) { const float r0 = (float)r4[q], k0 = (float)k4[q], v0 = (float)v4[q];
                 rr[q] = r0 + ((float)rp[q] - r0) * mur[q]; kx[q] = k0 + ((float)kp_[q] - k0) * muk[q]; vv[q] = v0 + ((float)vp[q] - v0) * muv[q];
                 kr[q] = kx[q] * kkc[q]; ss += kr[q] * kr[q]; }
-            ss = red16(ss); const float inrm = 1.f / fmaxf(sqrtf(ss), 1e-12f);
+            ss = red16(ss); const float inrm = rcpf_(fmaxf(__builtin_amdgcn_sqrtf(ss), 1e-12f));
             f32x4 o_kk, o_w, o_kp, o_bb, o_r, o_v;
             _Pragma("unroll") for (int q = 0; q < 4; ++q) { const float a = (float)a4[q]; const float kk = kr[q] * inrm;
                 o_kk[q] = kk; o_w[q] = (float)d4[q]; o_kp[q] = kx[q] * (1.f + (a - 1.f) * kac[q]); o_bb[q] = kk * a; o_r[q] = rr[q]; o_v[q] = vv[q]; }
@@ -490,7 +493,7 @@
             const f32x4 y4 = *(const f32x4*)(yL + s_ * 64 + ch); const f32x4 r4 = *(const f32x4*)(rrL + s_ * 64 + ch), p4 = *(const f32x4*)(kpL + s_ * 64 + ch), v4 = *(const f32x4*)(vvL + s_ * 64 + ch);
             const float mean = red16((y4[0] + y4[1]) + (y4[2] + y4[3])) * (1.f / 64.f);
             float vs = 0.f, bs = 0.f; _Pragma("unroll") for (int q = 0; q < 4; ++q) { const float d = y4[q] - mean; vs += d * d; bs += r4[q] * p4[q] * rkc[q]; }
-            const float rstd = 1.f / sqrtf(red16(vs) * (1.f / 64.f) + 64e-5f); bs = red16(bs);
+            const float rstd = rsqf_(red16(vs) * (1.f / 64.f) + 64e-5f); bs = red16(bs);
             const half4 g4 = *(const half4*)(GG + (size_t)m * 512 + col); half4 o;
             _Pragma("unroll") for (int q = 0; q < 4; ++q) o[q] = (h16)((((y4[q] - mean) * rstd * lw[q] + lb[q]) + bs * v4[q]) * (float)g4[q]);
             *(half4*)(MIX + (size_t)m * D + 256 + col) = o;
@@ -505,7 +508,7 @@
         float acc = 0.f;
         if (n < 127) { const h16* hr = HID + ((size_t)j * 1024 + rrow) * 256; const float* wj = w2 + (size_t)j * 256 * 64;
             for (int k = 0; k < 256; k += 8) { const half8 hv = *(const half8*)(hr + k); _Pragma("unroll") for (int q = 0; q < 8; ++q) acc += (float)hv[q] * wj[(k + q) * 64 + lane]; } }
-        if (j == 0) { const float ss = wave_sum(acc * acc); float y = acc * (1.f / sqrtf(ss * (1.f / 64.f) + 1e-6f)) * nkg[lane];
+        if (j == 0) { const float ss = wave_sum(acc * acc); float y = acc * rsqf_(ss * (1.f / 64.f) + 1e-6f) * nkg[lane];
             const float ang = (float)(16 * n + 31) * inv; const float cs = cosf(ang), sn = sinf(ang); const float o = __shfl_xor(y, 32); y = hi ? y * cs + o * sn : y * cs - o * sn;
             c.W<h16>(WS_KCMP)[((size_t)b * 128 + n) * 64 + lane] = (h16)(n < 127 ? y : 0.f); }
         else c.W<h16>(WS_VCMPT)[((size_t)b * 64 + lane) * 128 + n] = (h16)acc; }
@@ -515,22 +518,21 @@
     extern __shared__ __attribute__((aligned(16))) char lds[];
     cg::grid_group grid = cg::this_grid();
     Ctx c; c.out = p.out; c.ws = p.ws; c.lds = lds; c.ctl = (unsigned*)(p.ws + WS_CTL);
-    if (threadIdx.x < 28) ((const float**)(p.ws + WS_PTRS))[threadIdx.x] = p.in[threadIdx.x];
+    c.wave = __builtin_amdgcn_readfirstlane(threadIdx.x >> 6); c.lane = lane_id(); c.tid = c.wave * 64 + c.lane; c.gw = blockIdx.x * 8 + c.wave; c.ngw = gridDim.x * 8;
+    if (c.tid < 28) ((const float**)(p.ws + WS_PTRS))[c.tid] = p.in[c.tid];
     __threadfence(); __syncthreads();
-    c.tid = threadIdx.x; c.lane = c.tid & 63; c.wave = __builtin_amdgcn_readfirstlane(c.tid >> 6); c.gw = blockIdx.x * 8 + c.wave; c.ngw = gridDim.x * 8;
     h16* ACT = c.W<h16>(WS_ACT); h16* Z = c.W<h16>(WS_Z);
 
-#define PH() do { c.ws = launder_ptr(c.ws); c.out = launder_ptr(c.out); asm volatile("" : "+v"(c.tid)); c.lane = c.tid & 63; c.wave = __builtin_amdgcn_readfirstlane(c.tid >> 6); c.gw = blockIdx.x * 8 + c.wave; } while (0)
+#define PH() do { c.ws = launder_ptr(c.ws); c.out = launder_ptr(c.out); c.lane = lane_id(); asm volatile("" : "+v"(c.lane)); c.tid = c.wave * 64 + c.lane; c.gw = blockIdx.x * 8 + c.wave; } while (0)
     phase_mod(c);
 #pragma unroll 1
     for (int l = 0; l < DEPTH; ++l) {
         const float* mod_l = c.W<float>(WS_MOD) + (size_t)l * 8 * 6144;
-        const float* xin = l == 0 ? c.inp(I_X) : c.out;
         PH(); convert_weights(c, l);
         PH(); phase_cbias(c, l);
         if (l == 0) grid.sync();
         PH();
-        phase_norm(c, xin, c.inl(I_N1G, l, D), mod_l, 0, 1024);
+        phase_norm(c, l == 0 ? c.inp(I_X) : c.out, c.inl(I_N1G, l, D), mod_l, 0, 1024);
         grid.sync(); PH();
         phase_gemm(c, ACT, D, c.W<h16>(WS_WIN), D, D, 64, 13, EpiZ{Z, ZC});
         grid.sync(); PH();
@@ -538,11 +540,11 @@
         grid.sync(); PH();
         {
             unsigned* ctr = c.ctl + 16 * (2 * l);
-            for (;;) { const int it = next_item(ctr); if (it >= 8 + 384 + 1024) break; PH();
+            for (;;) { const int it = next_item(ctr, c.tid); if (it >= 8 + 384 + 1024) break; PH();
                 if (it < 8) { const int j = it >> 2, pm = it & 3;
-                    gemm_unit(c.W<h16>(j ? WS_VC : WS_KC), 1024, c.W<h16>(WS_W1) + (size_t)j * 256 * 2048, 2048, 2048, pm * 256, 0, (h16*)lds, EpiCmp{c.W<h16>(WS_HID) + (size_t)j * 1024 * 256, c.W<float>(WS_CBIAS) + j * 256}); }
+                    gemm_unit(c.tid, c.W<h16>(j ? WS_VC : WS_KC), 1024, c.W<h16>(WS_W1) + (size_t)j * 256 * 2048, 2048, 2048, pm * 256, 0, (h16*)lds, EpiCmp{c.W<h16>(WS_HID) + (size_t)j * 1024 * 256, c.W<float>(WS_CBIAS) + j * 256}); }
                 else if (it < 392) { const int u = it - 8, pm = u / 6, pn = u % 6;
-                    gemm_unit(c.W<h16>(WS_L16), 256, c.W<h16>(WS_WL), 256, 256, pm * 256, pn * 256, (h16*)lds, EpiLora{c.W<h16>(WS_DEC), c.W<h16>(WS_A), c.W<h16>(WS_G), c.inl(I_W0, l, 512), c.inl(I_A0, l, 512)}); }
+                    gemm_unit(c.tid, c.W<h16>(WS_L16), 256, c.W<h16>(WS_WL), 256, 256, pm * 256, pn * 256, (h16*)lds, EpiLora{c.W<h16>(WS_DEC), c.W<h16>(WS_A), c.W<h16>(WS_G), c.inl(I_W0, l, 512), c.inl(I_A0, l, 512)}); }
                 else dsa_select_item(c, 1023 - (it - 392)); }
         }
         grid.sync(); PH();
@@ -550,13 +552,13 @@
         grid.sync(); PH();
         {
             unsigned* ctr = c.ctl + 16 * (2 * l + 1);
-            for (;;) { const int it = next_item(ctr); if (it >= 64 + 512) break; PH();
+            for (;;) { const int it = next_item(ctr, c.tid); if (it >= 64 + 512) break; PH();
                 if (it < 64) rwkv_item(c, l, it);
                 else { const int a = it - 64; const int kind = a >> 8, idx = 255 - (a & 255); const int b = idx & 7, qb = idx >> 3; const int t0 = qb * 64 + c.wave * 8;
                     if (kind == 0) nsa_attn_wave(c, b, t0); else dsa_attn_wave(c, b, t0); } }
         }
         grid.sync(); PH();
-        phase_gemm(c, ACT, D, c.W<h16>(WS_WOUT), D, D, 64, 4, EpiRes{xin, c.out, mod_l + 2048});
+        phase_gemm(c, ACT, D, c.W<h16>(WS_WOUT), D, D, 64, 4, EpiRes{l == 0 ? c.inp(I_X) : c.out, c.out, mod_l + 2048});
         grid.sync(); PH();
         phase_norm(c, c.out, c.inl(I_N2G, l, D), mod_l, 3072, 4096);
         grid.sync(); PH();
```

Measured after the change: 3.727 ms. No clear change (-0.7%).
